# Optimization experiments

Measured on AMD Instinct MI355X. Metric: run time of the kernel, lower is better.

The kernel has to match this reference:

```python
"""Hybrid decoder layer with parallel head groups (Hymba-style integration).

One layer (DEPTH = 1) over the residual stream x: (BATCH, SEQ, D_MODEL) float32.
  h   = RMSNorm(x)
  P   = h @ w_in            single combined input projection, columns partitioned into
        [NSA q | NSA k/v for compressed, selected, window branches | NSA branch gates | gMLP u,v]
  A   = native sparse attention head group (16 query heads, 4 KV groups, ALiBi, QK-norm)
  Bm  = chunked gMLP spatial-gating head group (8 channel groups, causal 128x128 mixing per group)
  x   = x + concat(A, Bm) @ w_out
  x   = x + ConvFFN(RMSNorm(x))   gated MLP with causal depthwise conv (width 3) before the activation
Output: (BATCH, SEQ, D_MODEL).
"""
import numpy as np
import jax
import jax.numpy as jnp
from jax import lax

D_MODEL = 2048
BATCH = 4
SEQ = 4096
DEPTH = 1

D_MIX = D_MODEL
NSA_HEADS = 16
NSA_KV_GROUPS = 4
NSA_REP = NSA_HEADS // NSA_KV_GROUPS
HEAD_DIM = 64
NSA_WIDTH = NSA_HEADS * HEAD_DIM
GMLP_WIDTH = D_MIX - NSA_WIDTH
GMLP_GROUPS = 8
GMLP_GROUP_DIM = GMLP_WIDTH // GMLP_GROUPS
GMLP_CHUNK = 128
CMP_BLOCK = 32
CMP_STRIDE = 16
CMP_HIDDEN = 256
SEL_BLOCK = 64
SEL_TOPK = 16
WINDOW = 512
Q_BLOCK = 128
N_BRANCH = 3
Q_COLS = NSA_WIDTH
KV_COLS = NSA_KV_GROUPS * HEAD_DIM
GATE_COLS = NSA_HEADS * N_BRANCH
IN_COLS = Q_COLS + 6 * KV_COLS + GATE_COLS + 2 * GMLP_WIDTH
D_FF = 5632
CONV_WIDTH = 3
NORM_EPS = 1e-6
LN_EPS = 1e-5
NEG_BIG = -1e30
SEL_BIG = 1e9


def _rms_norm(x, w):
    xf = x.astype(jnp.float32)
    y = xf * lax.rsqrt(jnp.mean(xf * xf, axis=-1, keepdims=True) + NORM_EPS)
    return (y * w.astype(jnp.float32)).astype(x.dtype)


def _layer_norm(x, w, b):
    xf = x.astype(jnp.float32)
    mu = jnp.mean(xf, axis=-1, keepdims=True)
    var = jnp.mean(jnp.square(xf - mu), axis=-1, keepdims=True)
    y = (xf - mu) * lax.rsqrt(var + LN_EPS)
    return (y * w.astype(jnp.float32) + b.astype(jnp.float32)).astype(x.dtype)


def _masked_softmax(s, mask):
    s = jnp.where(mask, s, NEG_BIG)
    m = jnp.max(s, axis=-1, keepdims=True)
    e = jnp.where(mask, jnp.exp(s - m), 0.0)
    return e / jnp.maximum(jnp.sum(e, axis=-1, keepdims=True), 1e-30)


def _alibi_slopes(n):
    return np.power(2.0, -8.0 * np.arange(1, n + 1) / n).astype(np.float32)


def _cmp_sel_overlap(n_cmp, n_sel):
    start = np.arange(n_cmp)[:, None] * CMP_STRIDE
    s0 = np.arange(n_sel)[None, :] * SEL_BLOCK
    return ((start < s0 + SEL_BLOCK) & (start + CMP_BLOCK > s0)).astype(np.float32)


def _compress(raw, idx, pos, w1, w2):
    blk = raw[:, idx] + pos[None, None, :, None, :]
    b, n, l, g, d = blk.shape
    blk = blk.transpose(0, 3, 1, 2, 4).reshape(b, g, n, l * d)
    return jax.nn.gelu(blk @ w1) @ w2


def _nsa(q, kc_raw, vc_raw, ks, vs, kw, vw, gate_logits, q_norm_w, k_norm_w, cmp_pos, cmp_w1, cmp_w2):
    B, T, _ = q.shape
    G, R, Dh = NSA_KV_GROUPS, NSA_REP, HEAD_DIM
    n_cmp = (T - CMP_BLOCK) // CMP_STRIDE + 1
    n_sel = T // SEL_BLOCK
    k_sel = min(SEL_TOPK, n_sel)
    n_qb = T // Q_BLOCK

    q = _rms_norm(q.reshape(B, T, NSA_HEADS, Dh), q_norm_w) * (Dh ** -0.5)
    q = q.reshape(B, T, G, R, Dh).transpose(0, 2, 3, 1, 4)
    gates = jax.nn.sigmoid(gate_logits.astype(jnp.float32))
    gates = gates.reshape(B, T, G, R, N_BRANCH).transpose(0, 2, 3, 1, 4)

    def kv_heads(a):
        return a.reshape(B, T, G, Dh)

    idx_c = np.arange(n_cmp)[:, None] * CMP_STRIDE + np.arange(CMP_BLOCK)[None, :]
    kc = _rms_norm(_compress(kv_heads(kc_raw), idx_c, cmp_pos[0], cmp_w1[0], cmp_w2[0]), k_norm_w[0])
    vc = _compress(kv_heads(vc_raw), idx_c, cmp_pos[1], cmp_w1[1], cmp_w2[1])
    cmp_end = jnp.asarray(idx_c[:, -1].astype(np.int32))
    cmp_center = jnp.asarray(idx_c.mean(axis=1).astype(np.float32))
    overlap = jnp.asarray(_cmp_sel_overlap(n_cmp, n_sel))

    ks = _rms_norm(kv_heads(ks), k_norm_w[1]).transpose(0, 2, 1, 3).reshape(B, G, n_sel, SEL_BLOCK, Dh)
    vs = kv_heads(vs).transpose(0, 2, 1, 3).reshape(B, G, n_sel, SEL_BLOCK, Dh)

    pad = ((0, 0), (0, 0), (WINDOW, 0), (0, 0))
    kw = jnp.pad(_rms_norm(kv_heads(kw), k_norm_w[2]).transpose(0, 2, 1, 3), pad)
    vw = jnp.pad(kv_heads(vw).transpose(0, 2, 1, 3), pad)

    slopes = jnp.asarray(_alibi_slopes(NSA_HEADS).reshape(G, R))[None, :, :, None, None]
    b_idx = jnp.arange(B)[:, None, None, None]
    g_idx = jnp.arange(G)[None, :, None, None]
    sel_off = jnp.arange(SEL_BLOCK, dtype=jnp.int32)
    win_off = jnp.arange(WINDOW + Q_BLOCK, dtype=jnp.int32)
    blk_ids = jnp.arange(n_sel, dtype=jnp.int32)

    def attend_block(qb):
        q0 = qb * Q_BLOCK
        qblk = lax.dynamic_slice_in_dim(q, q0, Q_BLOCK, axis=3)
        gblk = lax.dynamic_slice_in_dim(gates, q0, Q_BLOCK, axis=3)
        t = q0 + jnp.arange(Q_BLOCK, dtype=jnp.int32)
        tf = t.astype(jnp.float32)

        s_c = jnp.einsum('bgrqd,bgnd->bgrqn', qblk, kc).astype(jnp.float32)
        s_c = s_c - slopes * (tf[:, None] - cmp_center[None, :])
        p_c = _masked_softmax(s_c, cmp_end[None, :] <= t[:, None])
        o_c = jnp.einsum('bgrqn,bgnd->bgrqd', p_c.astype(vc.dtype), vc)

        imp = jnp.einsum('bgrqn,nj->bgqj', p_c, overlap)
        cur = t[:, None] // SEL_BLOCK
        valid = blk_ids[None, :] <= cur
        forced = (blk_ids[None, :] == 0) | (blk_ids[None, :] == cur) | (blk_ids[None, :] == cur - 1)
        score = jnp.where(valid, jnp.where(forced, SEL_BIG, imp), -SEL_BIG)
        top_val, top_idx = lax.top_k(score, k_sel)
        kg = ks[b_idx, g_idx, top_idx]
        vg = vs[b_idx, g_idx, top_idx]
        pos = top_idx[..., None] * SEL_BLOCK + sel_off
        m_s = (top_val > -0.5 * SEL_BIG)[..., None] & (pos <= t[:, None, None])
        s_s = jnp.einsum('bgrqd,bgqkld->bgrqkl', qblk, kg).astype(jnp.float32)
        s_s = s_s - slopes[..., None] * (tf[:, None, None] - pos.astype(jnp.float32))[:, :, None]
        n_keys = k_sel * SEL_BLOCK
        p_s = _masked_softmax(s_s.reshape(B, G, R, Q_BLOCK, n_keys),
                              m_s.reshape(B, G, 1, Q_BLOCK, n_keys)).reshape(s_s.shape)
        o_s = jnp.einsum('bgrqkl,bgqkld->bgrqd', p_s.astype(vg.dtype), vg)

        kwb = lax.dynamic_slice_in_dim(kw, q0, WINDOW + Q_BLOCK, axis=2)
        vwb = lax.dynamic_slice_in_dim(vw, q0, WINDOW + Q_BLOCK, axis=2)
        posw = q0 - WINDOW + win_off
        dist = t[:, None] - posw[None, :]
        m_w = (posw[None, :] >= 0) & (dist >= 0) & (dist < WINDOW)
        s_w = jnp.einsum('bgrqd,bgkd->bgrqk', qblk, kwb).astype(jnp.float32)
        s_w = s_w - slopes * dist.astype(jnp.float32)
        p_w = _masked_softmax(s_w, m_w)
        o_w = jnp.einsum('bgrqk,bgkd->bgrqd', p_w.astype(vwb.dtype), vwb)

        o = gblk[..., 0:1] * o_c + gblk[..., 1:2] * o_s + gblk[..., 2:3] * o_w
        return o.astype(q.dtype)

    out = lax.map(attend_block, jnp.arange(n_qb, dtype=jnp.int32))
    return out.transpose(1, 0, 4, 2, 3, 5).reshape(B, T, NSA_WIDTH)


def _spatial_gating(z, ln_w, ln_b, sw, sb):
    B, T, _ = z.shape
    u, v = jnp.split(jax.nn.gelu(z), 2, axis=-1)
    v = _layer_norm(v, ln_w, ln_b)
    v = v.reshape(B, T // GMLP_CHUNK, GMLP_CHUNK, GMLP_GROUPS, GMLP_GROUP_DIM)
    causal = jnp.tril(jnp.ones((GMLP_CHUNK, GMLP_CHUNK), dtype=bool))
    w = jnp.where(causal[None], sw, jnp.zeros_like(sw))
    v_mix = jnp.einsum('gts,bnsgc->bntgc', w, v) + sb.T[None, None, :, :, None]
    return u * v_mix.reshape(B, T, GMLP_WIDTH)


def _conv_ffn(x, w_up, conv_w, conv_b, w_down):
    h = x @ w_up
    T = h.shape[1]
    hp = jnp.pad(h, ((0, 0), (CONV_WIDTH - 1, 0), (0, 0)))
    h = conv_b + sum(conv_w[k] * hp[:, k:k + T] for k in range(CONV_WIDTH))
    gate, up = jnp.split(h, 2, axis=-1)
    return (jax.nn.silu(gate) * up) @ w_down


def setup_inputs(seed: int = 0) -> dict:
    key = jax.random.key(seed)
    ks = jax.random.split(key, 18)
    f32 = jnp.float32
    nrm = lambda k, shape, s: jax.random.normal(k, shape, f32) * s
    return {
        "x": nrm(ks[0], (BATCH, SEQ, D_MODEL), 1.0),
        "attn_norm_w": 1.0 + nrm(ks[1], (D_MODEL,), 0.02),
        "w_in": nrm(ks[2], (D_MODEL, IN_COLS), D_MODEL ** -0.5),
        "q_norm_w": 1.0 + nrm(ks[3], (HEAD_DIM,), 0.02),
        "k_norm_w": 1.0 + nrm(ks[4], (N_BRANCH, HEAD_DIM), 0.02),
        "cmp_pos": nrm(ks[5], (2, CMP_BLOCK, HEAD_DIM), 0.1),
        "cmp_w1": nrm(ks[6], (2, CMP_BLOCK * HEAD_DIM, CMP_HIDDEN), (CMP_BLOCK * HEAD_DIM) ** -0.5),
        "cmp_w2": nrm(ks[7], (2, CMP_HIDDEN, HEAD_DIM), CMP_HIDDEN ** -0.5),
        "gmlp_ln_w": 1.0 + nrm(ks[8], (GMLP_WIDTH,), 0.02),
        "gmlp_ln_b": nrm(ks[9], (GMLP_WIDTH,), 0.02),
        "spatial_w": nrm(ks[10], (GMLP_GROUPS, GMLP_CHUNK, GMLP_CHUNK), 0.5 * GMLP_CHUNK ** -0.5),
        "spatial_b": 1.0 + nrm(ks[11], (GMLP_GROUPS, GMLP_CHUNK), 0.1),
        "w_out": nrm(ks[12], (D_MIX, D_MODEL), D_MIX ** -0.5),
        "ffn_norm_w": 1.0 + nrm(ks[13], (D_MODEL,), 0.02),
        "w_up": nrm(ks[14], (D_MODEL, 2 * D_FF), D_MODEL ** -0.5),
        "conv_w": nrm(ks[15], (CONV_WIDTH, 2 * D_FF), CONV_WIDTH ** -0.5),
        "conv_b": nrm(ks[16], (2 * D_FF,), 0.02),
        "w_down": nrm(ks[17], (D_FF, D_MODEL), D_FF ** -0.5),
    }


def reference(x, attn_norm_w, w_in, q_norm_w, k_norm_w, cmp_pos, cmp_w1, cmp_w2, gmlp_ln_w, gmlp_ln_b,
              spatial_w, spatial_b, w_out, ffn_norm_w, w_up, conv_w, conv_b, w_down):
    splits = [int(c) for c in np.cumsum([Q_COLS] + [KV_COLS] * 6 + [GATE_COLS])]
    for _ in range(DEPTH):
        h = _rms_norm(x, attn_norm_w)
        proj = h @ w_in
        q, kc, vc, ksl, vsl, kwn, vwn, gl, z = jnp.split(proj, splits, axis=-1)
        a = _nsa(q, kc, vc, ksl, vsl, kwn, vwn, gl, q_norm_w, k_norm_w, cmp_pos, cmp_w1, cmp_w2)
        b = _spatial_gating(z, gmlp_ln_w, gmlp_ln_b, spatial_w, spatial_b)
        x = x + jnp.concatenate([a, b], axis=-1) @ w_out
        x = x + _conv_ffn(_rms_norm(x, ffn_norm_w), w_up, conv_w, conv_b, w_down)
    return x
```

## Files before the change

kernel.hip:

```cpp
#include <hip/hip_runtime.h>
#include <cstdio>
#include <cstdint>

constexpr int D_MODEL = 2048, BATCH = 4, SEQ = 4096, MTOK = BATCH * SEQ;
constexpr int IN_COLS = 4656, NPROJ = 4864;
constexpr int D_FF = 5632, N_UP = 2 * D_FF;
constexpr int NBG = 16;
constexpr size_t KVSZ = (size_t)NBG * SEQ * 64;
constexpr float LOG2E = 1.4426950408889634f;

constexpr size_t MiB = 1u << 20;
constexpr size_t WS_CTL = 0;
constexpr size_t WS_WIN = 1 * MiB, WS_WOUT = 20 * MiB, WS_WUP = 28 * MiB, WS_WDOWN = 72 * MiB, WS_W1C = 94 * MiB;
constexpr size_t WS_SMALL = 96 * MiB;
constexpr size_t SM_BIASP = 0, SM_BIAS1 = 65536, SM_R2 = 131072, SM_W2T = 196608  , SM_SWB = 262144  , SM_RINV = 524288  , SM_INVW = 589824  ;
constexpr size_t WS_XN = 97 * MiB;
constexpr size_t WS_Q = 161 * MiB;
constexpr size_t WS_KV6 = 193 * MiB;
constexpr size_t WS_U = 241 * MiB, WS_GV = 273 * MiB;
constexpr size_t WS_GATES = 305 * MiB;
constexpr size_t WS_VSTAT = 308 * MiB;
constexpr size_t WS_KC = 310 * MiB, WS_VC = 310 * MiB + 524288;
constexpr size_t WS_HC = 311 * MiB;
constexpr size_t WS_AB = 315 * MiB;
constexpr size_t WS_SSQ = 379 * MiB;
constexpr size_t WS_G = 161 * MiB;
constexpr size_t WS_HID = 381 * MiB;
constexpr size_t WS_HLAST = 381 * MiB, WS_FIRST = 388 * MiB;
constexpr size_t WS_END = 469 * MiB;

#define LAS __attribute__((address_space(3)))
typedef unsigned short bf16_t;
typedef unsigned u32x4_t __attribute__((ext_vector_type(4)));
typedef unsigned u32x2_t __attribute__((ext_vector_type(2)));
typedef float f32x4_t __attribute__((ext_vector_type(4)));

__device__ __forceinline__ float bf2f(unsigned short h) { return __uint_as_float(((unsigned)h) << 16); }
__device__ __forceinline__ unsigned f2bf(float f) { unsigned u = __float_as_uint(f); return (u + 0x7fffu + ((u >> 16) & 1u)) >> 16; }
__device__ __forceinline__ unsigned pk2(float lo, float hi) { return f2bf(lo) | (f2bf(hi) << 16); }
__device__ __forceinline__ float gelu_tanh(float x) {
    const float u = 0.7978845608028654f * (x + 0.044715f * x * x * x);
    const float e = __builtin_amdgcn_exp2f(-2.8853900817779268f * u);
    return x * __builtin_amdgcn_rcpf(1.0f + e);
}
__device__ __forceinline__ float sigmoidf_(float x) { return __builtin_amdgcn_rcpf(1.0f + __builtin_amdgcn_exp2f(-LOG2E * x)); }
__device__ __forceinline__ float wave_sum(float v) {
#pragma unroll
    for (int o = 1; o < 64; o <<= 1) v += __shfl_xor(v, o);
    return v;
}
__device__ __forceinline__ void unpack8(u32x4_t r, float (&f)[8]) {
    f[0] = __uint_as_float(r.x << 16); f[1] = __uint_as_float(r.x & 0xffff0000u);
    f[2] = __uint_as_float(r.y << 16); f[3] = __uint_as_float(r.y & 0xffff0000u);
    f[4] = __uint_as_float(r.z << 16); f[5] = __uint_as_float(r.z & 0xffff0000u);
    f[6] = __uint_as_float(r.w << 16); f[7] = __uint_as_float(r.w & 0xffff0000u);
}

__device__ __forceinline__ int fresh_lane() { unsigned z_ = 0u; asm volatile("" : "+v"(z_)); return (int)__builtin_amdgcn_mbcnt_hi(~0u, __builtin_amdgcn_mbcnt_lo(~0u, z_)); }
__device__ __forceinline__ int fresh_tid(int wave_s) { return wave_s * 64 + fresh_lane(); }
namespace pg8 {
#define PG8_LAS __attribute__((address_space(3)))
typedef unsigned short bf16_t;
typedef short bf16x8 __attribute__((ext_vector_type(8)));
typedef float f32x4 __attribute__((ext_vector_type(4)));
typedef unsigned u32x4 __attribute__((ext_vector_type(4)));
constexpr int BM = 256, BK = 64, HALF = 128, HTB = HALF * BK * 2  , STAGE_BYTES = 8 * HTB, NXCD = 8, WGM = 8;

__host__ __device__ __forceinline__ int lds_byte(int r, int c) { const int st = (r >> 4) * 2 + (c >> 5), rr = r & 15, cc = c & 31, ob = rr * 64 + cc * 2; return st * 1024 + (ob ^ (((ob >> 9) & 1) << 5)); }
__host__ __device__ __forceinline__ void stage_rc(int b, int& R, int& C) { const int st = b / 1024, sb = b % 1024, swz = sb ^ (((sb >> 9) & 1) << 5); R = (st >> 1) * 16 + swz / 64; C = (st & 1) * 32 + (swz % 64) / 2; }
__host__ __device__ __forceinline__ int perm32(int rho) { const int n = rho >> 4, i = rho & 15; return 8 * (i >> 2) + 4 * n + (i & 3); }

struct Unit { int pm, pn; };
struct Gemm { const bf16_t* A; const bf16_t* Bt; int M, N, K, lda; };

struct StaticOrder {
    int nM, nN, nwg, G, c;
    __host__ __device__ void init(int M, int N, int G_, int c_) { nM = M / BM; nN = N / BM; nwg = nM * nN; G = G_; c = c_; }
    __host__ __device__ bool next(int i, Unit& u) const {
        const long L = (long)i * G + c; if (L >= nwg) return false;
        int wgid = (int)L; { const int q = nwg / NXCD, r = nwg % NXCD, xcd = wgid % NXCD, off = wgid / NXCD; wgid = (xcd < r ? xcd * (q + 1) : r * (q + 1) + (xcd - r) * q) + off; }
        const int nig = WGM * nN, gid = wgid / nig, fm = gid * WGM, gsz = (nM - fm) < WGM ? (nM - fm) : WGM;
        u.pm = fm + ((wgid % nig) % gsz); u.pn = (wgid % nig) / gsz; return true;
    }
    __device__ __forceinline__ void a_ready(const Unit&) const {}
    __device__ __forceinline__ void done(const Unit&) const {}
};

__device__ __forceinline__ unsigned cvt_pk_bf16(float lo, float hi) { unsigned r; asm volatile("v_cvt_pk_bf16_f32 %0, %1, %2" : "=v"(r) : "v"(lo), "v"(hi)); return r; }

struct EpiProj {
    static constexpr bool PERM = true, AFTER_DRAIN = false, PERMA = false;
    bf16_t* Q; bf16_t* KV6; bf16_t* U; bf16_t* GV; float* GATES; float* VSTAT; const float* q_norm_w; const float* k_norm_w;
    __device__ __forceinline__ void operator()(const f32x4 (&acc)[2][2][4][2], const Unit& u, int wr, int wc, int fr, int fq) const {
        const int pn = u.pn, row0 = u.pm * BM + wr * 64 + fr;
        if (pn < 10) {
            const bool normed = (pn < 4) || pn == 6 || pn == 8;
            const float* w = pn < 4 ? q_norm_w : (k_norm_w + (pn == 6 ? 64 : 128));
            const float sc = pn < 4 ? 0.125f * LOG2E : 1.0f;
            f32x4 wv[2][2];
#pragma unroll
            for (int bj = 0; bj < 2; ++bj)
#pragma unroll
                for (int n = 0; n < 2; ++n) wv[bj][n] = normed ? (*(const f32x4*)(w + 32 * bj + 8 * fq + 4 * n)) * sc : (f32x4){1.f, 1.f, 1.f, 1.f};
#pragma unroll
            for (int ai = 0; ai < 2; ++ai)
#pragma unroll
                for (int m = 0; m < 4; ++m) {
                    const int row = row0 + ai * HALF + m * 16;
                    float r = 1.f;
                    if (normed) {
                        float ss = 0.f;
#pragma unroll
                        for (int bj = 0; bj < 2; ++bj)
#pragma unroll
                            for (int n = 0; n < 2; ++n) { const f32x4 x = acc[ai][bj][m][n]; ss += (x[0] * x[0] + x[1] * x[1]) + (x[2] * x[2] + x[3] * x[3]); }
                        ss += __shfl_xor(ss, 16); ss += __shfl_xor(ss, 32);
                        r = __builtin_amdgcn_rsqf(ss * (1.0f / 64.0f) + 1e-6f);
                    }
                    bf16_t* dst;
                    if (pn < 4) dst = Q + (size_t)row * 1024 + pn * 256 + wc * 64 + 8 * fq;
                    else { const int b = row >> 12, t = row & 4095; dst = KV6 + (size_t)(pn - 4) * KVSZ + ((size_t)((b * 4 + wc) * 4096 + t)) * 64 + 8 * fq; }
#pragma unroll
                    for (int bj = 0; bj < 2; ++bj) {
                        const f32x4 v0 = acc[ai][bj][m][0] * r * wv[bj][0], v1 = acc[ai][bj][m][1] * r * wv[bj][1];
                        u32x4 o; o.x = cvt_pk_bf16(v0[0], v0[1]); o.y = cvt_pk_bf16(v0[2], v0[3]); o.z = cvt_pk_bf16(v1[0], v1[1]); o.w = cvt_pk_bf16(v1[2], v1[3]);
                        *(u32x4*)(dst + 32 * bj) = o;
                    }
                }
        } else if (pn < 18) {
            const bool isv = pn >= 14; const int ct = isv ? pn - 14 : pn - 10;
            bf16_t* base = (isv ? GV : U) + ct * 256 + wc * 64 + 8 * fq;
#pragma unroll
            for (int ai = 0; ai < 2; ++ai)
#pragma unroll
                for (int m = 0; m < 4; ++m) {
                    const int row = row0 + ai * HALF + m * 16; float s1 = 0.f, s2 = 0.f;
#pragma unroll
                    for (int bj = 0; bj < 2; ++bj) {
                        f32x4 v0 = acc[ai][bj][m][0], v1 = acc[ai][bj][m][1];
#pragma unroll
                        for (int e = 0; e < 4; ++e) { v0[e] = gelu_tanh(v0[e]); v1[e] = gelu_tanh(v1[e]); s1 += v0[e] + v1[e]; s2 += v0[e] * v0[e] + v1[e] * v1[e]; }
                        u32x4 o; o.x = cvt_pk_bf16(v0[0], v0[1]); o.y = cvt_pk_bf16(v0[2], v0[3]); o.z = cvt_pk_bf16(v1[0], v1[1]); o.w = cvt_pk_bf16(v1[2], v1[3]);
                        *(u32x4*)(base + (size_t)row * 1024 + 32 * bj) = o;
                    }
                    if (isv) {
                        s1 += __shfl_xor(s1, 16); s1 += __shfl_xor(s1, 32); s2 += __shfl_xor(s2, 16); s2 += __shfl_xor(s2, 32);
                        if (fq == 0) { float* p = VSTAT + ((size_t)row * 16 + ct * 4 + wc) * 2; p[0] = s1; p[1] = s2; }
                    }
                }
        } else {
            if (wc == 0) {
#pragma unroll
                for (int ai = 0; ai < 2; ++ai)
#pragma unroll
                    for (int m = 0; m < 4; ++m) {
                        const int row = row0 + ai * HALF + m * 16;
#pragma unroll
                        for (int bj = 0; bj < 2; ++bj)
#pragma unroll
                            for (int n = 0; n < 2; ++n) {
                                const int L = 32 * bj + 8 * fq + 4 * n;
                                if (L < 48) { f32x4 v = acc[ai][bj][m][n]; f32x4 o; o[0] = sigmoidf_(v[0]); o[1] = sigmoidf_(v[1]); o[2] = sigmoidf_(v[2]); o[3] = sigmoidf_(v[3]); *(f32x4*)(GATES + (size_t)row * 48 + L) = o; }
                            }
                    }
            }
        }
    }
};
struct EpiCmp {
    static constexpr bool PERM = true, AFTER_DRAIN = false, PERMA = false;
    bf16_t* HC; const float* bias1;
    __device__ __forceinline__ void operator()(const f32x4 (&acc)[2][2][4][2], const Unit& u, int wr, int wc, int fr, int fq) const {
        const int row0 = u.pm * BM + wr * 64 + fr, col0 = wc * 32 + 8 * fq;
        f32x4 bv[2][2];
#pragma unroll
        for (int bj = 0; bj < 2; ++bj)
#pragma unroll
            for (int n = 0; n < 2; ++n) bv[bj][n] = *(const f32x4*)(bias1 + u.pn * 256 + col0 + bj * HALF + 4 * n);
#pragma unroll
        for (int ai = 0; ai < 2; ++ai)
#pragma unroll
            for (int m = 0; m < 4; ++m) { bf16_t* rowp = HC + (size_t)(row0 + ai * HALF + m * 16) * 256 + col0;
#pragma unroll
                for (int bj = 0; bj < 2; ++bj) { f32x4 v0 = acc[ai][bj][m][0] + bv[bj][0], v1 = acc[ai][bj][m][1] + bv[bj][1];
#pragma unroll
                    for (int e = 0; e < 4; ++e) { v0[e] = gelu_tanh(v0[e]); v1[e] = gelu_tanh(v1[e]); }
                    u32x4 o; o.x = cvt_pk_bf16(v0[0], v0[1]); o.y = cvt_pk_bf16(v0[2], v0[3]); o.z = cvt_pk_bf16(v1[0], v1[1]); o.w = cvt_pk_bf16(v1[2], v1[3]);
                    *(u32x4*)(rowp + bj * HALF) = o; } }
    }
};
struct CmpOrder {
    int c, G;
    __device__ bool next(int i, Unit& u) const { const int L = i * G + c; if (L >= 32) return false; u.pm = L; u.pn = L >> 4; return true; }
    __device__ __forceinline__ void a_ready(const Unit&) const {}
    __device__ __forceinline__ void done(const Unit&) const {}
};
struct EpiRes1 {
    static constexpr bool PERM = true, AFTER_DRAIN = false, PERMA = false;
    const float* RINV; const float* INVW; bf16_t* X1b; float* SSQ;
    __device__ __forceinline__ void operator()(const f32x4 (&acc)[2][2][4][2], const Unit& u, int wr, int wc, int fr, int fq) const {
        const int row0 = u.pm * BM + wr * 64 + fr, col0 = u.pn * BM + wc * 32 + 8 * fq;
        f32x4 iw[2][2];
#pragma unroll
        for (int bj = 0; bj < 2; ++bj)
#pragma unroll
            for (int n = 0; n < 2; ++n) iw[bj][n] = *(const f32x4*)(INVW + col0 + bj * HALF + n * 4);
#pragma unroll
        for (int ai = 0; ai < 2; ++ai) {
            u32x4 xin[4][2]; float ri[4];
#pragma unroll
            for (int m = 0; m < 4; ++m) { ri[m] = RINV[row0 + ai * HALF + m * 16];
#pragma unroll
                for (int bj = 0; bj < 2; ++bj) xin[m][bj] = *(const u32x4*)(X1b + (size_t)(row0 + ai * HALF + m * 16) * D_MODEL + col0 + bj * HALF); }
            __builtin_amdgcn_sched_barrier(0);
#pragma unroll
            for (int m = 0; m < 4; ++m) { const int row = row0 + ai * HALF + m * 16; const size_t off = (size_t)row * D_MODEL + col0; float ss = 0.f;
#pragma unroll
                for (int bj = 0; bj < 2; ++bj) { const u32x4 w_ = xin[m][bj];
                    f32x4 x0, x1; x0[0] = __uint_as_float(w_.x << 16); x0[1] = __uint_as_float(w_.x & 0xffff0000u); x0[2] = __uint_as_float(w_.y << 16); x0[3] = __uint_as_float(w_.y & 0xffff0000u);
                    x1[0] = __uint_as_float(w_.z << 16); x1[1] = __uint_as_float(w_.z & 0xffff0000u); x1[2] = __uint_as_float(w_.w << 16); x1[3] = __uint_as_float(w_.w & 0xffff0000u);
                    const f32x4 v0 = x0 * ri[m] * iw[bj][0] + acc[ai][bj][m][0], v1 = x1 * ri[m] * iw[bj][1] + acc[ai][bj][m][1];
                    ss += ((v0[0] * v0[0] + v0[1] * v0[1]) + (v0[2] * v0[2] + v0[3] * v0[3])) + ((v1[0] * v1[0] + v1[1] * v1[1]) + (v1[2] * v1[2] + v1[3] * v1[3]));
                    u32x4 w; w.x = cvt_pk_bf16(v0[0], v0[1]); w.y = cvt_pk_bf16(v0[2], v0[3]); w.z = cvt_pk_bf16(v1[0], v1[1]); w.w = cvt_pk_bf16(v1[2], v1[3]); *(u32x4*)(X1b + off + bj * HALF) = w; }
                ss += __shfl_xor(ss, 16); ss += __shfl_xor(ss, 32);
                if (fq == 0) SSQ[(size_t)row * 32 + u.pn * 4 + wc] = ss; }
            __builtin_amdgcn_sched_barrier(0);
        }
    }
};
struct EpiUpV1 {
    static constexpr bool PERM = true, AFTER_DRAIN = false, PERMA = false;
    bf16_t* HID; const float* R2;
    __device__ __forceinline__ void operator()(const f32x4 (&acc)[2][2][4][2], const Unit& u, int wr, int wc, int fr, int fq) const {
        const int row0 = u.pm * BM + wr * 64 + fr, col0 = u.pn * BM + wc * 32 + 8 * fq;
#pragma unroll
        for (int ai = 0; ai < 2; ++ai)
#pragma unroll
            for (int m = 0; m < 4; ++m) { const int row = row0 + ai * HALF + m * 16; const float r = R2[row]; bf16_t* rowp = HID + (size_t)row * N_UP + col0;
#pragma unroll
                for (int bj = 0; bj < 2; ++bj) { const f32x4 v0 = acc[ai][bj][m][0] * r, v1 = acc[ai][bj][m][1] * r;
                    u32x4 o; o.x = cvt_pk_bf16(v0[0], v0[1]); o.y = cvt_pk_bf16(v0[2], v0[3]); o.z = cvt_pk_bf16(v1[0], v1[1]); o.w = cvt_pk_bf16(v1[2], v1[3]);
                    *(u32x4*)(rowp + bj * HALF) = o; } }
    }
};
struct EpiDown {
    static constexpr bool PERM = true, AFTER_DRAIN = false, PERMA = false;
    float* out; const bf16_t* X1b;
    __device__ __forceinline__ void operator()(const f32x4 (&acc)[2][2][4][2], const Unit& u, int wr, int wc, int fr, int fq) const {
        const int row0 = u.pm * BM + wr * 64 + fr, col0 = u.pn * BM + wc * 32 + 8 * fq;
#pragma unroll
        for (int ai = 0; ai < 2; ++ai) {
            u32x4 xin[4][2];
#pragma unroll
            for (int m = 0; m < 4; ++m)
#pragma unroll
                for (int bj = 0; bj < 2; ++bj) xin[m][bj] = *(const u32x4*)(X1b + (size_t)(row0 + ai * HALF + m * 16) * D_MODEL + col0 + bj * HALF);
            __builtin_amdgcn_sched_barrier(0);
#pragma unroll
            for (int m = 0; m < 4; ++m) { const size_t off = (size_t)(row0 + ai * HALF + m * 16) * D_MODEL + col0;
#pragma unroll
                for (int bj = 0; bj < 2; ++bj) { const u32x4 w = xin[m][bj];
                    f32x4 v0, v1; v0[0] = __uint_as_float(w.x << 16); v0[1] = __uint_as_float(w.x & 0xffff0000u); v0[2] = __uint_as_float(w.y << 16); v0[3] = __uint_as_float(w.y & 0xffff0000u);
                    v1[0] = __uint_as_float(w.z << 16); v1[1] = __uint_as_float(w.z & 0xffff0000u); v1[2] = __uint_as_float(w.w << 16); v1[3] = __uint_as_float(w.w & 0xffff0000u);
                    *(f32x4*)(out + off + bj * HALF) = v0 + acc[ai][bj][m][0]; *(f32x4*)(out + off + bj * HALF + 4) = v1 + acc[ai][bj][m][1]; } }
            __builtin_amdgcn_sched_barrier(0);
        }
    }
};
__device__ __forceinline__ unsigned f2bf_(float f) { unsigned u = __float_as_uint(f); return (u + 0x7fffu + ((u >> 16) & 1u)) >> 16; }
typedef float f32x2 __attribute__((ext_vector_type(2)));
struct EpiUpConv {
    static constexpr bool PERM = true, AFTER_DRAIN = false, PERMA = true;
    bf16_t* G; const float* R2; const float* cw; const float* cb; float* HLAST; float* FIRST; PG8_LAS unsigned char* xlds;
    __device__ __forceinline__ void prefetch(const Unit& u, int par, const int wave_s) const {
        const int lane_ = fresh_lane();
        PG8_LAS float* Wl = (PG8_LAS float*)xlds + (par ? 3344 : 2048);
#pragma unroll
        for (int i2 = 0; i2 < 2; ++i2) { const int i = wave_s * 64 + lane_ + 512 * i2, k = i >> 8, p = i & 255, c = (p < 128 ? 0 : D_FF - 128) + u.pn * 128 + p;
            const float* src = k < 3 ? cw + (unsigned)(k * N_UP + c) : cb + (unsigned)c;
            __builtin_amdgcn_global_load_lds((const unsigned*)src, (PG8_LAS unsigned*)(Wl + wave_s * 64 + 512 * i2), 4, 0, 0); }
        if (wave_s < 4) __builtin_amdgcn_global_load_lds((const unsigned*)(R2 + u.pm * BM + wave_s * 64 + lane_), (PG8_LAS unsigned*)(Wl + 1024 + wave_s * 64), 4, 0, 0);
    }
    __device__ __forceinline__ void run(const f32x4 (&acc)[2][2][4][2], const Unit& u, const Unit& nxt, const bool has_next, const int par, int wr, int wc, const int wave_s) const {
        unsigned z_ = 0u; asm volatile("" : "+v"(z_));
        const int lane_ = (int)__builtin_amdgcn_mbcnt_hi(~0u, __builtin_amdgcn_mbcnt_lo(~0u, z_)); const int fr = lane_ & 15, fq = lane_ >> 4;
        const int row0 = u.pm * BM + wr * 64 + 4 * fr;
        PG8_LAS float* X = (PG8_LAS float*)xlds;
        PG8_LAS float* Wl = X + (par ? 3344 : 2048);
        PG8_LAS float* R2L = Wl + 1024;
        const unsigned tile = (unsigned)(u.pm * (N_UP / 256) + u.pn);
        asm volatile("s_waitcnt vmcnt(8)" ::: "memory"); __builtin_amdgcn_s_barrier(); asm volatile("" ::: "memory");
        if (has_next) prefetch(nxt, par ^ 1, wave_s);
        if (fr == 15) {
#pragma unroll
            for (int ai = 0; ai < 2; ++ai) { const int sg = 2 * ai + wr; const float r2a = R2L[ai * HALF + wr * 64 + 62], r2b = R2L[ai * HALF + wr * 64 + 63];
#pragma unroll
                for (int mm = 0; mm < 2; ++mm)
#pragma unroll
                for (int bj = 0; bj < 2; ++bj)
#pragma unroll
                    for (int n = 0; n < 2; ++n) { const f32x4 h = acc[ai][bj][2 + mm][n] * (mm ? r2b : r2a);
                        *(PG8_LAS f32x4*)(X + ((sg * 4 + wc) * 2 + mm) * 64 + bj * 32 + 8 * fq + 4 * n) = h;
                        if (ai == 1 && wr == 1) *(f32x4*)(HLAST + (unsigned)((tile * 2 + mm) * 256 + bj * HALF + wc * 32 + 8 * fq + 4 * n)) = h; } }
        }
        asm volatile("s_waitcnt lgkmcnt(0)" ::: "memory"); __builtin_amdgcn_s_barrier(); asm volatile("" ::: "memory");
        const int cbase = u.pn * 128 + wc * 32 + 8 * fq;
        const bool seq_start = (u.pm & 15) == 0;
#pragma unroll
        for (int ai = 0; ai < 2; ++ai) {
            const int sg = 2 * ai + wr;
            const f32x4 rs = *(PG8_LAS const f32x4*)(R2L + ai * HALF + wr * 64 + 4 * fr);
            const bool defer = (ai == 0) && (wr == 0) && !seq_start && (fr == 0);
            unsigned pk[2][4][2];
#pragma unroll
            for (int n = 0; n < 2; ++n) {
#pragma unroll
                for (int e2 = 0; e2 < 2; ++e2) {
                    asm volatile("" ::: "memory"); __builtin_amdgcn_sched_barrier(0);
                    PG8_LAS const f32x2* wp = (PG8_LAS const f32x2*)(Wl + wc * 32 + 8 * fq + 4 * n + 2 * e2);
                    const f32x2 wg0 = wp[0], wg1 = wp[128], wg2 = wp[256], bg = wp[384], wu0 = wp[64], wu1 = wp[192], wu2 = wp[320], bu = wp[448];
                    f32x2 hg1 = {0.f, 0.f}, hg2 = {0.f, 0.f}, hu1 = {0.f, 0.f}, hu2 = {0.f, 0.f};
                    if (ai == 1 || wr == 1) { PG8_LAS const f32x2* xp = (PG8_LAS const f32x2*)(X + (((sg - 1) * 4 + wc) * 2) * 64 + 8 * fq + 4 * n + 2 * e2); hg2 = xp[0]; hg1 = xp[32]; hu2 = xp[16]; hu1 = xp[48]; }
                    f32x2 vg[4], vu[4], cg[4], cu[4];
#pragma unroll
                    for (int m = 0; m < 4; ++m) { const f32x2 r2 = {rs[m], rs[m]};
                        vg[m] = (f32x2){acc[ai][0][m][n][2 * e2], acc[ai][0][m][n][2 * e2 + 1]} * r2; vu[m] = (f32x2){acc[ai][1][m][n][2 * e2], acc[ai][1][m][n][2 * e2 + 1]} * r2; }
#define EPI_SHR1(old_, v_) (f32x2){__uint_as_float(__builtin_amdgcn_update_dpp(__float_as_uint((old_).x), __float_as_uint((v_).x), 0x111, 0xf, 0xf, false)), __uint_as_float(__builtin_amdgcn_update_dpp(__float_as_uint((old_).y), __float_as_uint((v_).y), 0x111, 0xf, 0xf, false))}
                    const f32x2 pg1 = EPI_SHR1(hg1, vg[3]), pg2 = EPI_SHR1(hg2, vg[2]), pu1 = EPI_SHR1(hu1, vu[3]), pu2 = EPI_SHR1(hu2, vu[2]);
#undef EPI_SHR1
                    cg[0] = bg + wg0 * pg2 + wg1 * pg1 + wg2 * vg[0]; cu[0] = bu + wu0 * pu2 + wu1 * pu1 + wu2 * vu[0];
                    cg[1] = bg + wg0 * pg1 + wg1 * vg[0] + wg2 * vg[1]; cu[1] = bu + wu0 * pu1 + wu1 * vu[0] + wu2 * vu[1];
                    cg[2] = bg + wg0 * vg[0] + wg1 * vg[1] + wg2 * vg[2]; cu[2] = bu + wu0 * vu[0] + wu1 * vu[1] + wu2 * vu[2];
                    cg[3] = bg + wg0 * vg[1] + wg1 * vg[2] + wg2 * vg[3]; cu[3] = bu + wu0 * vu[1] + wu1 * vu[2] + wu2 * vu[3];
                    if (defer) {
#pragma unroll
                        for (int m = 0; m < 2; ++m) { float* fp = FIRST + (unsigned)((tile * 2 + m) * 256 + wc * 32 + 8 * fq + 4 * n + 2 * e2); *(f32x2*)fp = cg[m]; *(f32x2*)(fp + HALF) = cu[m]; }
                    }
#pragma unroll
                    for (int m = 0; m < 4; ++m) {
                        const f32x2 t = cg[m] * (f32x2){-LOG2E, -LOG2E};
                        f32x2 sg_ = {__builtin_amdgcn_exp2f(t.x), __builtin_amdgcn_exp2f(t.y)};
                        sg_ = sg_ + (f32x2){1.0f, 1.0f};
                        const f32x2 rc = {__builtin_amdgcn_rcpf(sg_.x), __builtin_amdgcn_rcpf(sg_.y)};
                        const f32x2 gv = cg[m] * rc * cu[m];
                        pk[n][m][e2] = cvt_pk_bf16(gv.x, gv.y);
                    }
                }
            }
#pragma unroll
            for (int m = 0; m < 4; ++m)
                if (!(m < 2 && defer)) { u32x4 o; o.x = pk[0][m][0]; o.y = pk[0][m][1]; o.z = pk[1][m][0]; o.w = pk[1][m][1]; *(u32x4*)(G + (unsigned)((row0 + ai * HALF + m) * D_FF + cbase)) = o; }
        }
    }
};
template <class Epi, class Sched, bool ALIGN_EPI = false, bool SP2 = false>
__device__ __forceinline__ void gemm_phase(PG8_LAS unsigned char* lds, const Gemm g, const Sched& S, const Epi& E, const int wave_s) {
    const int tid = fresh_tid(wave_s), wid = wave_s, lane = tid & 63,
          wr = wid >> 2, wc = wid & 3, fr = lane & 15, fq = lane >> 4;
    const int K = g.K, nt = K / BK;
    unsigned voffA[2], voffB[2];
#pragma unroll
    for (int i = 0; i < 2; ++i) { int R, C; stage_rc(tid * 16 + i * 8192, R, C); const int Rb = Epi::PERM ? ((R & ~31) + perm32(R & 31)) : R;
        const int Ra = Epi::PERMA ? ((R & ~63) + 4 * (R & 15) + ((R >> 4) & 3)) : R;
        voffA[i] = (unsigned)(Ra * g.lda + C) * 2u; voffB[i] = (unsigned)(Rb * K + C) * 2u; }
    const size_t kstep = (size_t)(BK * 2);
    const size_t hstepA = (size_t)HALF * g.lda * 2, hstepB = (size_t)HALF * K * 2;
    const size_t tstepA = 2 * hstepA, tstepB = 2 * hstepB;
    const unsigned ldsw = (unsigned)wid * 1024u;
    const int aoff = lds_byte(wr * 64 + fr, fq * 8), boff = lds_byte(wc * 32 + fr, fq * 8);
#define PG8_SA(b, h) (((b) * 2 + (h)) * HTB)
#define PG8_SB(b, h) ((4 + (b) * 2 + (h)) * HTB)
#define PG8_STAGE(bufoff, gbase, voff) do { _Pragma("unroll") for (int _i = 0; _i < 2; ++_i) \
        __builtin_amdgcn_global_load_lds((const unsigned*)((const char*)(gbase) + (voff)[_i]), (PG8_LAS unsigned*)(lds + (bufoff) + ldsw + _i * 8192), 16, 0, 0); } while (0)
#define PG8_LDA(dst, b, h) do { _Pragma("unroll") for (int m = 0; m < 4; ++m) _Pragma("unroll") for (int k = 0; k < 2; ++k) dst[m][k] = *(const PG8_LAS bf16x8*)(lds + PG8_SA(b, h) + aoff + m * 2048 + k * 1024); } while (0)
#define PG8_LDB(dst, b, h) do { _Pragma("unroll") for (int n = 0; n < 2; ++n) _Pragma("unroll") for (int k = 0; k < 2; ++k) dst[n][k] = *(const PG8_LAS bf16x8*)(lds + PG8_SB(b, h) + boff + n * 2048 + k * 1024); } while (0)
#define PG8_MMA(ai, bj, At, Bt) do { __builtin_amdgcn_s_setprio(1); _Pragma("unroll") for (int m = 0; m < 4; ++m) _Pragma("unroll") for (int n = 0; n < 2; ++n) _Pragma("unroll") for (int k = 0; k < 2; ++k) \
        acc[ai][bj][m][n] = __builtin_amdgcn_mfma_f32_16x16x32_bf16(Bt[n][k], At[m][k], acc[ai][bj][m][n], 0, 0, 0); __builtin_amdgcn_s_setprio(0); } while (0)
#define PG8_WAIT_V(n) asm volatile("s_waitcnt vmcnt(" #n ")" ::: "memory")
#define PG8_WAIT_L(n) asm volatile("s_waitcnt lgkmcnt(" #n ")" ::: "memory")
#define PG8_BAR __builtin_amdgcn_s_barrier()
#define PG8_SCHED __builtin_amdgcn_sched_barrier(0)
    Unit cur, nxt; int ui = 0;
    if (!S.next(0, cur)) return;
    f32x4 acc[2][2][4][2];
#pragma unroll
    for (int a = 0; a < 2; ++a)
#pragma unroll
        for (int b = 0; b < 2; ++b)
#pragma unroll
            for (int m = 0; m < 4; ++m)
#pragma unroll
                for (int n = 0; n < 2; ++n) acc[a][b][m][n] = (f32x4){0.f, 0.f, 0.f, 0.f};
    bf16x8 At[4][2], B0[2][2], B1[2][2];
    const char* cA = (const char*)g.A + (size_t)cur.pm * tstepA; const char* cB = (const char*)g.Bt + (size_t)cur.pn * tstepB;
    S.a_ready(cur);
    if constexpr (Epi::PERMA) E.prefetch(cur, 0, wave_s);
    if constexpr (SP2) {
        PG8_STAGE(PG8_SB(0, 0), cB, voffB); PG8_STAGE(PG8_SB(0, 1), cB + hstepB, voffB); PG8_STAGE(PG8_SA(0, 0), cA, voffA); PG8_STAGE(PG8_SA(0, 1), cA + hstepA, voffA);
        if (wr == 1) PG8_BAR;
        PG8_WAIT_V(2); PG8_BAR;
        PG8_STAGE(PG8_SB(1, 0), cB + kstep, voffB); PG8_STAGE(PG8_SA(1, 0), cA + kstep, voffA); PG8_STAGE(PG8_SB(1, 1), cB + hstepB + kstep, voffB);
        PG8_WAIT_V(6); PG8_BAR;
    } else {
        PG8_STAGE(PG8_SB(0, 0), cB, voffB); PG8_STAGE(PG8_SA(0, 0), cA, voffA); PG8_STAGE(PG8_SB(0, 1), cB + hstepB, voffB); PG8_STAGE(PG8_SA(0, 1), cA + hstepA, voffA);
        if (wr == 1) PG8_BAR;
        PG8_WAIT_V(4); PG8_BAR;
        PG8_STAGE(PG8_SB(1, 0), cB + kstep, voffB); PG8_STAGE(PG8_SA(1, 0), cA + kstep, voffA); PG8_STAGE(PG8_SB(1, 1), cB + hstepB + kstep, voffB);
        PG8_WAIT_V(6); PG8_BAR;
    }
    for (;;) {
        const bool has_next = S.next(ui + 1, nxt);
        const char* nA = has_next ? (const char*)g.A + (size_t)nxt.pm * tstepA : cA; const char* nB = has_next ? (const char*)g.Bt + (size_t)nxt.pn * tstepB : cB;
        for (int t = 0; t < nt; t += 2) {
            const bool last = (t == nt - 2);
            const char* a1 = cA + (size_t)(t + 1) * kstep;
            const char* a2 = last ? nA : cA + (size_t)(t + 2) * kstep; const char* b2 = last ? nB : cB + (size_t)(t + 2) * kstep;
            const char* a3 = a2 + kstep; const char* b3 = b2 + kstep;
            if (last && has_next) S.a_ready(nxt);
            if constexpr (SP2) {
            PG8_LDB(B0, 0, 0); PG8_LDB(B1, 0, 1); PG8_SCHED; PG8_LDA(At, 0, 0); PG8_STAGE(PG8_SA(1, 1), a1 + hstepA, voffA);
            PG8_WAIT_V(8); PG8_WAIT_L(0); PG8_BAR; PG8_MMA(0, 0, At, B0); PG8_MMA(0, 1, At, B1); PG8_BAR; PG8_SCHED;
            PG8_LDA(At, 0, 1); PG8_STAGE(PG8_SB(0, 0), b2, voffB); PG8_STAGE(PG8_SB(0, 1), b2 + hstepB, voffB); PG8_STAGE(PG8_SA(0, 0), a2, voffA);
            PG8_WAIT_V(8); PG8_WAIT_L(0); PG8_BAR; PG8_MMA(1, 0, At, B0); PG8_MMA(1, 1, At, B1); PG8_BAR; PG8_SCHED;
            PG8_LDB(B0, 1, 0); PG8_LDB(B1, 1, 1); PG8_SCHED; PG8_LDA(At, 1, 0); PG8_STAGE(PG8_SA(0, 1), a2 + hstepA, voffA);
            PG8_WAIT_V(8); PG8_WAIT_L(0); PG8_BAR; PG8_MMA(0, 0, At, B0); PG8_MMA(0, 1, At, B1); PG8_BAR; PG8_SCHED;
            PG8_LDA(At, 1, 1); PG8_STAGE(PG8_SB(1, 0), b3, voffB); PG8_STAGE(PG8_SB(1, 1), b3 + hstepB, voffB); PG8_STAGE(PG8_SA(1, 0), a3, voffA);
            PG8_WAIT_V(8); PG8_WAIT_L(0); PG8_BAR; PG8_MMA(1, 0, At, B0); PG8_MMA(1, 1, At, B1); PG8_BAR; PG8_SCHED;
            } else {
            PG8_LDB(B0, 0, 0); PG8_SCHED; PG8_LDA(At, 0, 0); PG8_STAGE(PG8_SA(1, 1), a1 + hstepA, voffA);
            PG8_WAIT_L(8); PG8_BAR; PG8_WAIT_L(0); PG8_MMA(0, 0, At, B0); PG8_BAR; PG8_SCHED;
            PG8_LDB(B1, 0, 1); PG8_STAGE(PG8_SB(0, 0), b2, voffB);
            PG8_BAR; PG8_WAIT_L(0); PG8_MMA(0, 1, At, B1); PG8_BAR;
            PG8_LDA(At, 0, 1); PG8_STAGE(PG8_SA(0, 0), a2, voffA);
            PG8_BAR; PG8_WAIT_L(0); PG8_MMA(1, 0, At, B0); PG8_BAR; PG8_SCHED;
            PG8_STAGE(PG8_SB(0, 1), b2 + hstepB, voffB);
            PG8_WAIT_V(6); PG8_BAR; PG8_MMA(1, 1, At, B1); PG8_BAR;
            PG8_LDB(B0, 1, 0); PG8_SCHED; PG8_LDA(At, 1, 0); PG8_STAGE(PG8_SA(0, 1), a2 + hstepA, voffA);
            PG8_WAIT_L(8); PG8_BAR; PG8_WAIT_L(0); PG8_MMA(0, 0, At, B0); PG8_BAR; PG8_SCHED;
            PG8_LDB(B1, 1, 1); PG8_STAGE(PG8_SB(1, 0), b3, voffB);
            PG8_BAR; PG8_WAIT_L(0); PG8_MMA(0, 1, At, B1); PG8_BAR;
            PG8_LDA(At, 1, 1); PG8_STAGE(PG8_SA(1, 0), a3, voffA);
            PG8_BAR; PG8_WAIT_L(0); PG8_MMA(1, 0, At, B0); PG8_BAR; PG8_SCHED;
            PG8_STAGE(PG8_SB(1, 1), b3 + hstepB, voffB);
            PG8_WAIT_V(6); PG8_BAR; PG8_MMA(1, 1, At, B1); PG8_BAR;
            }
        }
        if constexpr (ALIGN_EPI) { if (wr == 0) PG8_BAR; }
        if constexpr (Epi::PERMA) { E.run(acc, cur, nxt, has_next, ui & 1, wr, wc, wave_s); S.done(cur); }
        else if constexpr (!Epi::AFTER_DRAIN) { E(acc, cur, wr, wc, fr, fq); S.done(cur); }
        if (!has_next) break;
#pragma unroll
        for (int a = 0; a < 2; ++a)
#pragma unroll
            for (int b = 0; b < 2; ++b)
#pragma unroll
                for (int m = 0; m < 4; ++m)
#pragma unroll
                    for (int n = 0; n < 2; ++n) acc[a][b][m][n] = (f32x4){0.f, 0.f, 0.f, 0.f};
        cur = nxt; cA = nA; cB = nB; ++ui;
        if constexpr (ALIGN_EPI) { if (wr == 1) PG8_BAR; }
    }
    PG8_WAIT_V(0);
    if constexpr (!ALIGN_EPI) { if (wr == 0) PG8_BAR; }
    PG8_BAR;
    if constexpr (Epi::AFTER_DRAIN) { E.fused(acc, cur, wr, wc, fr, fq, lds, wid, lane); S.done(cur); }
#undef PG8_SA
#undef PG8_SB
#undef PG8_STAGE
#undef PG8_LDA
#undef PG8_LDB
#undef PG8_MMA
#undef PG8_WAIT_V
#undef PG8_WAIT_L
#undef PG8_BAR
#undef PG8_SCHED
}
}
constexpr int NWAVES = 8;
template <class RowMap>
__device__ __forceinline__ void transpose_item(const float* __restrict__ W, int K, int N, bf16_t* WT, const float* __restrict__ kscale, RowMap rm, LAS float* scr, int item, int lane) {
    const int nblk = (N + 31) / 32, kb = item / nblk, nb = item % nblk, k0 = 64 * kb, n0 = 32 * nb;
    const int nr = n0 + (lane & 31);
    float v[32];
#pragma unroll
    for (int i = 0; i < 32; ++i) { const int kk = 2 * i + (lane >> 5); v[i] = (nr < N) ? __builtin_nontemporal_load(W + (size_t)(k0 + kk) * N + nr) : 0.f; }
    if (kscale) {
#pragma unroll
        for (int i = 0; i < 32; ++i) v[i] *= kscale[k0 + 2 * i + (lane >> 5)];
    }
#pragma unroll
    for (int i = 0; i < 32; ++i) scr[(2 * i + (lane >> 5)) * 33 + (lane & 31)] = v[i];
    asm volatile("s_waitcnt lgkmcnt(0)" ::: "memory");
    const int c = lane & 7;
#pragma unroll
    for (int j = 0; j < 4; ++j) { const int nl = (lane >> 3) + 8 * j, n = n0 + nl;
        if (n < N) { const LAS float* s = scr + (8 * c) * 33 + nl;
            u32x4_t o; o.x = pk2(s[0 * 33], s[1 * 33]); o.y = pk2(s[2 * 33], s[3 * 33]); o.z = pk2(s[4 * 33], s[5 * 33]); o.w = pk2(s[6 * 33], s[7 * 33]);
            *(u32x4_t*)(WT + (size_t)rm(n) * K + k0 + 8 * c) = o; } }
    asm volatile("s_waitcnt lgkmcnt(0)" ::: "memory");
}
struct RmIdent { __device__ __forceinline__ int operator()(int n) const { return n; } };
struct RmWin {
    __device__ __forceinline__ int operator()(int c) const {
        const int nc = c < 2560 ? c : (c < 2608 ? 4608 + (c - 2560) : 2560 + (c - 2608));
        const int tile = nc >> 8, L = nc & 255, wc = L >> 6, bj = (L >> 5) & 1, j = L & 31;
        return tile * 256 + 128 * bj + 32 * wc + j;
    }
};
struct RmWup {
    __device__ __forceinline__ int operator()(int c) const { const int up = c >= D_FF, cc = up ? c - D_FF : c; return (cc >> 7) * 256 + up * 128 + (cc & 127); }
};

struct Ptrs {
    const float* in[18]; float* out; unsigned char* ws;
};

__device__ __forceinline__ void p0_prologue(const Ptrs& P, LAS unsigned char* lds, int vcu, int G, const int wave) {
    const int lane = fresh_lane();
    LAS float* scr = (LAS float*)(lds + wave * 16384);
    const int gw = vcu * NWAVES + wave, NGW = G * NWAVES;
    unsigned char* ws = P.ws;
    bf16_t* WinT = (bf16_t*)(ws + WS_WIN); bf16_t* WoutT = (bf16_t*)(ws + WS_WOUT); bf16_t* WupT = (bf16_t*)(ws + WS_WUP); bf16_t* WdownT = (bf16_t*)(ws + WS_WDOWN); bf16_t* W1cT = (bf16_t*)(ws + WS_W1C);
    const float* x = P.in[0]; const float* attn_norm_w = P.in[1]; const float* w_in = P.in[2]; const float* cmp_pos = P.in[5]; const float* cmp_w1 = P.in[6];
    const float* w_out = P.in[12]; const float* ffn_norm_w = P.in[13]; const float* w_up = P.in[14]; const float* w_down = P.in[17];
    constexpr int I_IN = 32 * 146, I_W1 = 32 * 8, I_W2 = 4 * 2;
    constexpr int NITEMS = I_IN + 2 * I_W1 + 2 * I_W2;
    (void)w_out; (void)w_up; (void)w_down; (void)ffn_norm_w; (void)WoutT; (void)WupT; (void)WdownT;
    for (int it = gw; it < NITEMS; it += NGW) {
        int r = it;
        if (r < I_IN) { transpose_item(w_in, 2048, IN_COLS, WinT, nullptr, RmWin(), scr, r, lane); continue; } r -= I_IN;
        if (r < I_W1) { transpose_item(cmp_w1, 2048, 256, W1cT, nullptr, RmIdent(), scr, r, lane); continue; } r -= I_W1;
        if (r < I_W1) { transpose_item(cmp_w1 + (size_t)2048 * 256, 2048, 256, W1cT + (size_t)256 * 2048, nullptr, RmIdent(), scr, r, lane); continue; } r -= I_W1;
        { const int kv = r >= I_W2 ? 1 : 0; transpose_item(P.in[7] + (size_t)kv * 256 * 64, 256, 64, (bf16_t*)(ws + WS_SMALL + SM_W2T) + (size_t)kv * 64 * 256, nullptr, RmIdent(), scr, r - kv * I_W2, lane); }
    }
    for (int i = gw * 64 + lane; i < 8 * 16384; i += NGW * 64) { const int t = (i >> 7) & 127, sx = i & 127; ((bf16_t*)(ws + WS_SMALL + SM_SWB))[i] = (bf16_t)(sx <= t ? f2bf(P.in[10][i]) : 0u); }
    for (int p = gw; p < 256; p += NGW) {
        const int L = 64 * ((p >> 5) & 3) + 32 * (p >> 7) + (p & 31);
        if (L >= 48) { u32x4_t z = {0u, 0u, 0u, 0u}; u32x4_t* d = (u32x4_t*)(WinT + (size_t)(18 * 256 + p) * 2048);
#pragma unroll
            for (int j = 0; j < 4; ++j) d[lane + 64 * j] = z; }
    }
    bf16_t* XN = (bf16_t*)(ws + WS_XN);
    for (int m = gw; m < MTOK; m += 2 * NGW) {
        const int m2 = m + NGW;
        const f32x4_t* xr = (const f32x4_t*)(x + (size_t)m * D_MODEL) + lane;
        const f32x4_t* xr2 = (const f32x4_t*)(x + (size_t)(m2 < MTOK ? m2 : m) * D_MODEL) + lane;
        f32x4_t v[8], v2[8]; float s = 0.f, s2 = 0.f;
#pragma unroll
        for (int j = 0; j < 8; ++j) { v[j] = __builtin_nontemporal_load(xr + 64 * j); v2[j] = __builtin_nontemporal_load(xr2 + 64 * j); }
#pragma unroll
        for (int j = 0; j < 8; ++j) { s += (v[j][0] * v[j][0] + v[j][1] * v[j][1]) + (v[j][2] * v[j][2] + v[j][3] * v[j][3]); s2 += (v2[j][0] * v2[j][0] + v2[j][1] * v2[j][1]) + (v2[j][2] * v2[j][2] + v2[j][3] * v2[j][3]); }
        const float ms1 = wave_sum(s) * (1.0f / D_MODEL) + 1e-6f, ms2 = wave_sum(s2) * (1.0f / D_MODEL) + 1e-6f;
        const float r = __builtin_amdgcn_rsqf(ms1), r2 = __builtin_amdgcn_rsqf(ms2);
        if (lane == 0) { float* rinv = (float*)(ws + WS_SMALL + SM_RINV); rinv[m] = ms1 * r; if (m2 < MTOK) rinv[m2] = ms2 * r2; }
        u32x2_t* o8 = (u32x2_t*)(XN + (size_t)m * D_MODEL) + lane; u32x2_t* o82 = (u32x2_t*)(XN + (size_t)m2 * D_MODEL) + lane;
#pragma unroll
        for (int j = 0; j < 8; ++j) { const f32x4_t w = ((const f32x4_t*)attn_norm_w)[lane + 64 * j];
            u32x2_t o; o.x = pk2(v[j][0] * r * w[0], v[j][1] * r * w[1]); o.y = pk2(v[j][2] * r * w[2], v[j][3] * r * w[3]); o8[64 * j] = o;
            if (m2 < MTOK) { u32x2_t q; q.x = pk2(v2[j][0] * r2 * w[0], v2[j][1] * r2 * w[1]); q.y = pk2(v2[j][2] * r2 * w[2], v2[j][3] * r2 * w[3]); o82[64 * j] = q; } }
    }
    for (int i = gw * 64 + lane; i < D_MODEL; i += NGW * 64) ((float*)(ws + WS_SMALL + SM_INVW))[i] = 1.0f / attn_norm_w[i];
    float* BIASP = (float*)(ws + WS_SMALL + SM_BIASP);
    for (int it = gw; it < 64; it += NGW) {
        const int kv = it >> 5, kc = it & 31; f32x4_t a = {0.f, 0.f, 0.f, 0.f};
        const float* pp = cmp_pos + kv * 2048 + kc * 64; const float* w1 = cmp_w1 + ((size_t)kv * 2048 + kc * 64) * 256;
        for (int k = 0; k < 64; ++k) { const f32x4_t w = ((const f32x4_t*)(w1 + (size_t)k * 256))[lane]; a += w * pp[k]; }
        ((f32x4_t*)(BIASP + (size_t)it * 256))[lane] = a;
    }
}

__device__ __forceinline__ void bias1_stage(unsigned char* ws, int idx  ) {
    const float* BIASP = (const float*)(ws + WS_SMALL + SM_BIASP); float* BIAS1 = (float*)(ws + WS_SMALL + SM_BIAS1);
    const int kv = idx >> 8, j = idx & 255; float s = 0.f;
    for (int kc = 0; kc < 32; ++kc) s += BIASP[(size_t)(kv * 32 + kc) * 256 + j];
    BIAS1[idx] = s;
}
__device__ __forceinline__ void cmp2_row(const Ptrs& P, int R, int lane) {
    unsigned char* ws = P.ws; const bf16_t* HC = (const bf16_t*)(ws + WS_HC);
    const int kv = R >> 12, rr = R & 4095, n = rr & 255;
    bf16_t* dst = (bf16_t*)(ws + (kv ? WS_VC : WS_KC)) + (size_t)rr * 64 + lane;
    if (n == 255) { *dst = 0; return; }
    const float* w2 = P.in[7] + (size_t)kv * 256 * 64;
    const u32x2_t hr = *(const u32x2_t*)(HC + (size_t)R * 256 + 4 * lane);
    float h[4] = {__uint_as_float(hr.x << 16), __uint_as_float(hr.x & 0xffff0000u), __uint_as_float(hr.y << 16), __uint_as_float(hr.y & 0xffff0000u)};
    float o = 0.f;
    for (int jj = 0; jj < 64; ++jj) {
#pragma unroll
        for (int i = 0; i < 4; ++i) o += __shfl(h[i], jj) * w2[(size_t)(4 * jj + i) * 64 + lane];
    }
    if (kv == 0) { const float ss = wave_sum(o * o); o *= __builtin_amdgcn_rsqf(ss * (1.0f / 64.0f) + 1e-6f) * P.in[4][lane]; }
    *dst = (bf16_t)f2bf(o);
}

__device__ __forceinline__ void gmlp_unit_v1(const Ptrs& P, LAS unsigned char* lds, int unit, const int wave_s) {
    unsigned char* ws = P.ws; const int tid = fresh_tid(wave_s);
    const int g = unit & 7, chunk = (unit >> 3) & 31, b = unit >> 8; const int m0 = b * SEQ + chunk * 128;
    LAS float* vn = (LAS float*)lds; LAS float* Wl = (LAS float*)(lds + 65536); LAS float* st = (LAS float*)(lds + 131072);
    const bf16_t* GV = (const bf16_t*)(ws + WS_GV); const bf16_t* U = (const bf16_t*)(ws + WS_U); const float* VSTAT = (const float*)(ws + WS_VSTAT);
    bf16_t* AB = (bf16_t*)(ws + WS_AB);
    const float* ln_w = P.in[8]; const float* ln_b = P.in[9]; const float* sw = P.in[10]; const float* sb = P.in[11];
    if (tid < 128) { const float* p = VSTAT + (size_t)(m0 + tid) * 32; float s1 = 0.f, s2 = 0.f;
#pragma unroll
        for (int i = 0; i < 16; ++i) { s1 += p[2 * i]; s2 += p[2 * i + 1]; }
        const float mean = s1 * (1.0f / 1024.0f); float var = s2 * (1.0f / 1024.0f) - mean * mean; var = var < 0.f ? 0.f : var;
        st[2 * tid] = mean; st[2 * tid + 1] = __builtin_amdgcn_rsqf(var + 1e-5f); }
    for (int i = 0; i < 32; ++i) { const int idx = tid + 512 * i, t = idx >> 7, s = idx & 127; Wl[idx] = (s <= t) ? sw[(size_t)g * 16384 + idx] : 0.f; }
    __syncthreads();
#pragma unroll
    for (int i = 0; i < 4; ++i) { const int idx = tid + 512 * i, s = idx >> 4, c8 = idx & 15;
        const u32x4_t raw = *(const u32x4_t*)(GV + (size_t)(m0 + s) * 1024 + g * 128 + 8 * c8); float f[8]; unpack8(raw, f);
        const float mean = st[2 * s], rstd = st[2 * s + 1];
#pragma unroll
        for (int e = 0; e < 8; ++e) { const int c = g * 128 + 8 * c8 + e; vn[s * 128 + 8 * c8 + e] = (f[e] - mean) * rstd * ln_w[c] + ln_b[c]; } }
    __syncthreads();
    const int c = tid & 127, tq = tid >> 7;
    for (int i = 0; i < 8; ++i) {
        const int t0 = 4 * (tq + 4 * i); float a0 = 0.f, a1 = 0.f, a2 = 0.f, a3 = 0.f;
        for (int s4 = 0; s4 <= t0; s4 += 4) {
            const f32x4_t w0 = *(const LAS f32x4_t*)(Wl + (t0 + 0) * 128 + s4), w1 = *(const LAS f32x4_t*)(Wl + (t0 + 1) * 128 + s4), w2 = *(const LAS f32x4_t*)(Wl + (t0 + 2) * 128 + s4), w3 = *(const LAS f32x4_t*)(Wl + (t0 + 3) * 128 + s4);
#pragma unroll
            for (int k = 0; k < 4; ++k) { const float v = vn[(s4 + k) * 128 + c]; a0 += w0[k] * v; a1 += w1[k] * v; a2 += w2[k] * v; a3 += w3[k] * v; }
        }
        const float av[4] = {a0, a1, a2, a3};
#pragma unroll
        for (int k = 0; k < 4; ++k) { const int t = t0 + k; const size_t row = (size_t)(m0 + t);
            const float uu = bf2f(U[row * 1024 + g * 128 + c]); AB[row * 2048 + 1024 + g * 128 + c] = (bf16_t)f2bf(uu * (av[k] + sb[g * 128 + t])); }
    }
    __syncthreads();
}

__device__ __forceinline__ void conv_item(const Ptrs& P, int b, int idx) {
    const int t = idx / 704, c8 = idx % 704, c0 = 8 * c8, j = c0 >> 7, i0 = c0 & 127;
    const bf16_t* HID = (const bf16_t*)(P.ws + WS_HID); const float* cw = P.in[15]; const float* cb = P.in[16];
    float gt[8], up[8];
#pragma unroll
    for (int e = 0; e < 8; ++e) { gt[e] = cb[c0 + e]; up[e] = cb[D_FF + c0 + e]; }
#pragma unroll
    for (int k = 0; k < 3; ++k) { const int tt = t - 2 + k; if (tt < 0) continue;
        float hg[8], hu[8]; unpack8(*(const u32x4_t*)(HID + (size_t)tt * N_UP + 256 * j + i0), hg); unpack8(*(const u32x4_t*)(HID + (size_t)tt * N_UP + 256 * j + 128 + i0), hu);
#pragma unroll
        for (int e = 0; e < 8; ++e) { gt[e] += cw[(size_t)k * N_UP + c0 + e] * hg[e]; up[e] += cw[(size_t)k * N_UP + D_FF + c0 + e] * hu[e]; } }
    float r[8];
#pragma unroll
    for (int e = 0; e < 8; ++e) r[e] = gt[e] * sigmoidf_(gt[e]) * up[e];
    u32x4_t o; o.x = pk2(r[0], r[1]); o.y = pk2(r[2], r[3]); o.z = pk2(r[4], r[5]); o.w = pk2(r[6], r[7]);
    *(u32x4_t*)((bf16_t*)(P.ws + WS_G) + ((size_t)b * SEQ + t) * D_FF + c0) = o;
}

constexpr int LW_CH = 32;
constexpr int LW_OUT = 32 * 64, LW_UP = 32 * 352, LW_DOWN = 88 * 64, LW_C_OUT = LW_OUT / LW_CH, LW_C_UP = LW_UP / LW_CH, LW_C_DOWN = LW_DOWN / LW_CH, LW_CHUNKS = LW_C_OUT + LW_C_UP + LW_C_DOWN;
static_assert(LW_OUT % LW_CH == 0 && LW_UP % LW_CH == 0 && LW_DOWN % LW_CH == 0, "late weight items per chunk");
template <class RowMap>
__device__ __forceinline__ void lw_load(float (&v)[32], const float* __restrict__ W, int N, int item, int lane) {
    const int nblk = N / 32, kb = item / nblk, nb = item % nblk;
    const float* p = W + (size_t)(64 * kb + (lane >> 5)) * N + 32 * nb + (lane & 31);
#pragma unroll
    for (int i = 0; i < 32; ++i) v[i] = __builtin_nontemporal_load(p + (size_t)(2 * i) * N);
}
template <class RowMap>
__device__ __forceinline__ void lw_store(const float (&v)[32], int K, int N, bf16_t* WT, const float* __restrict__ kscale, RowMap rm, LAS float* scr, int item, int lane) {
    const int nblk = N / 32, kb = item / nblk, nb = item % nblk, k0 = 64 * kb, n0 = 32 * nb;
    const int c = lane & 7;
    f32x4_t sc0 = {1.f, 1.f, 1.f, 1.f}, sc1 = sc0;
    if (kscale) { sc0 = *(const f32x4_t*)(kscale + k0 + 8 * c); sc1 = *(const f32x4_t*)(kscale + k0 + 8 * c + 4); }
#pragma unroll
    for (int i = 0; i < 32; ++i) scr[(2 * i + (lane >> 5)) * 33 + (lane & 31)] = v[i];
    asm volatile("s_waitcnt lgkmcnt(0)" ::: "memory");
#pragma unroll
    for (int j = 0; j < 4; ++j) { const int nl = (lane >> 3) + 8 * j; const LAS float* s = scr + (8 * c) * 33 + nl;
        u32x4_t o; o.x = pk2(s[0 * 33] * sc0[0], s[1 * 33] * sc0[1]); o.y = pk2(s[2 * 33] * sc0[2], s[3 * 33] * sc0[3]); o.z = pk2(s[4 * 33] * sc1[0], s[5 * 33] * sc1[1]); o.w = pk2(s[6 * 33] * sc1[2], s[7 * 33] * sc1[3]);
        *(u32x4_t*)(WT + (size_t)rm(n0 + nl) * K + k0 + 8 * c) = o; }
    asm volatile("s_waitcnt lgkmcnt(0)" ::: "memory");
}
template <class RowMap>
__device__ __forceinline__ void lw_run(const float* __restrict__ W, int K, int N, bf16_t* WT, const float* __restrict__ kscale, RowMap rm, LAS float* scr, int item0, int wave, int lane) {
    float va[32], vb[32];
    lw_load<RowMap>(va, W, N, item0 + wave, lane);
    lw_load<RowMap>(vb, W, N, item0 + wave + 8, lane);  lw_store(va, K, N, WT, kscale, rm, scr, item0 + wave, lane);
    lw_load<RowMap>(va, W, N, item0 + wave + 16, lane); lw_store(vb, K, N, WT, kscale, rm, scr, item0 + wave + 8, lane);
    lw_load<RowMap>(vb, W, N, item0 + wave + 24, lane); lw_store(va, K, N, WT, kscale, rm, scr, item0 + wave + 16, lane);
    lw_store(vb, K, N, WT, kscale, rm, scr, item0 + wave + 24, lane);
}
__device__ __forceinline__ void late_weight_chunk(const Ptrs& P, LAS unsigned char* lds, int chunk, const int wave) {
    const int lane = fresh_lane();
    LAS float* scr = (LAS float*)(lds + wave * 16384);
    unsigned char* ws = P.ws;
    if (chunk < LW_C_UP) lw_run(P.in[14], 2048, N_UP, (bf16_t*)(ws + WS_WUP), P.in[13], RmWup(), scr, chunk * LW_CH, wave, lane);
    else if (chunk < LW_C_UP + LW_C_DOWN) lw_run(P.in[17], D_FF, 2048, (bf16_t*)(ws + WS_WDOWN), nullptr, RmIdent(), scr, (chunk - LW_C_UP) * LW_CH, wave, lane);
    else lw_run(P.in[12], 2048, 2048, (bf16_t*)(ws + WS_WOUT), nullptr, RmIdent(), scr, (chunk - LW_C_UP - LW_C_DOWN) * LW_CH, wave, lane);
}

namespace nsa {
using bf16x8 = __attribute__((ext_vector_type(8))) short;
using s16x4 = __attribute__((ext_vector_type(4))) short;
using f32x16 = __attribute__((ext_vector_type(16))) float;
typedef float f32x2_t __attribute__((ext_vector_type(2))); typedef __bf16 bf16x2_t __attribute__((ext_vector_type(2)));
constexpr int L_K = 0, L_V = 16384, L_WSF = 32768, L_OST = 34816, L_IMP = 100352, L_MASK = 116736, L_WU = 117248, L_END = 117312;
constexpr int SLOTB = 8192;
constexpr float THR = 8.0f;
#define NSA_SBAR() __builtin_amdgcn_sched_barrier(0)
__device__ __forceinline__ int crow(int r, int hi) { return (r & 3) + 8 * (r >> 2) + 4 * hi; }
__device__ __forceinline__ void glds16(const void* gbase  , unsigned voff  , unsigned lds_dst) { unsigned keep;
    asm volatile("s_mov_b32 %0, m0\n\ts_mov_b32 m0, %3\n\ts_nop 0\n\tglobal_load_lds_dwordx4 %1, %2\n\ts_mov_b32 m0, %0" : "=&s"(keep) : "v"(voff), "s"(gbase), "s"(lds_dst) : "memory"); }
__device__ __forceinline__ unsigned cvtpk_s(float lo, float hi) { f32x2_t v = {lo, hi}; bf16x2_t b = __builtin_convertvector(v, bf16x2_t); return __builtin_bit_cast(unsigned, b); }
#define NSA_WAIT_BAR() asm volatile("s_waitcnt vmcnt(0) lgkmcnt(0)\n\ts_barrier" ::: "memory")

__device__ __forceinline__ void qkt(f32x16& p0, f32x16& p1, LAS const char* Kslot, const bf16x8 (&qr)[4], int r32, int hi) {
    LAS const char* kb = Kslot + hi * 1024 + r32 * 16;
#pragma unroll
    for (int d0 = 0; d0 < 4; ++d0) {
        const bf16x8 b0 = *(LAS const bf16x8*)(kb + d0 * 2048);
        const bf16x8 b1 = *(LAS const bf16x8*)(kb + d0 * 2048 + 512);
        p0 = __builtin_amdgcn_mfma_f32_32x32x16_bf16(b0, qr[d0], p0, 0, 0, 0); p1 = __builtin_amdgcn_mfma_f32_32x32x16_bf16(b1, qr[d0], p1, 0, 0, 0);
    }
}
struct VFrag { s16x4 lo[2][4], hi[2][4]; };
__device__ __forceinline__ void vload(VFrag& f, int vb) {
#pragma unroll
    for (int d0 = 0; d0 < 2; ++d0)
#pragma unroll
        for (int ks = 0; ks < 4; ++ks) {
            asm volatile("ds_read_b64_tr_b16 %0,%1 offset:%c2" : "=&v"(f.lo[d0][ks]) : "v"(vb), "i"(d0 * 4096 + ks * 1024) : "memory");
            asm volatile("ds_read_b64_tr_b16 %0,%1 offset:%c2" : "=&v"(f.hi[d0][ks]) : "v"(vb), "i"(d0 * 4096 + ks * 1024 + 512) : "memory"); }
}
__device__ __forceinline__ void pvmma(f32x16 (&o)[2], VFrag& f, bf16x8 pa0, bf16x8 pa1, bf16x8 pa2, bf16x8 pa3) {
    asm volatile("s_waitcnt lgkmcnt(0)" : "+v"(f.lo[0][0]), "+v"(f.lo[0][1]), "+v"(f.lo[0][2]), "+v"(f.lo[0][3]), "+v"(f.hi[0][0]), "+v"(f.hi[0][1]), "+v"(f.hi[0][2]), "+v"(f.hi[0][3]) :: "memory");
    asm volatile("" : "+v"(f.lo[1][0]), "+v"(f.lo[1][1]), "+v"(f.lo[1][2]), "+v"(f.lo[1][3]), "+v"(f.hi[1][0]), "+v"(f.hi[1][1]), "+v"(f.hi[1][2]), "+v"(f.hi[1][3]));
    NSA_SBAR();
#pragma unroll
    for (int d0 = 0; d0 < 2; ++d0) {
#define NSA_PK(k) (bf16x8){f.lo[d0][k][0], f.lo[d0][k][1], f.lo[d0][k][2], f.lo[d0][k][3], f.hi[d0][k][0], f.hi[d0][k][1], f.hi[d0][k][2], f.hi[d0][k][3]}
        o[d0] = __builtin_amdgcn_mfma_f32_32x32x16_bf16(pa0, NSA_PK(0), o[d0], 0, 0, 0);
        o[d0] = __builtin_amdgcn_mfma_f32_32x32x16_bf16(pa1, NSA_PK(1), o[d0], 0, 0, 0);
        o[d0] = __builtin_amdgcn_mfma_f32_32x32x16_bf16(pa2, NSA_PK(2), o[d0], 0, 0, 0);
        o[d0] = __builtin_amdgcn_mfma_f32_32x32x16_bf16(pa3, NSA_PK(3), o[d0], 0, 0, 0);
#undef NSA_PK
    }
}
__device__ __forceinline__ void pv(f32x16 (&o)[2], int vb, bf16x8 pa0, bf16x8 pa1, bf16x8 pa2, bf16x8 pa3) { VFrag f; vload(f, vb); pvmma(o, f, pa0, pa1, pa2, pa3); }
__device__ __forceinline__ float rowmax32(const f32x16& p0, const f32x16& p1) {
    float a = __builtin_fmaxf(p0[0], p1[0]);
#pragma unroll
    for (int r = 1; r < 16; ++r) a = __builtin_fmaxf(a, __builtin_fmaxf(p0[r], p1[r]));
    auto rr = __builtin_amdgcn_permlane32_swap(__float_as_uint(a), __float_as_uint(a), false, false);
    return __builtin_fmaxf(__uint_as_float(rr[0]), __uint_as_float(rr[1]));
}
struct State { float m, l; f32x16 o[2]; };
__device__ __forceinline__ void state_init(State& s) { s.m = -1e30f; s.l = 0.f; s.o[0] = f32x16{}; s.o[1] = f32x16{}; }

template <int BMUL, int MASK, bool LOADV>
__device__ __forceinline__ void tile_scores(f32x16& p0, f32x16& p1, LAS const char* Kslot, const bf16x8 (&qr)[4], const f32x16& bk, float c0, float b32, int lim, int r32, int hi, VFrag& vf, int vb) {
#pragma unroll
    for (int r = 0; r < 16; ++r) { const float b = (BMUL == 1) ? bk[r] + c0 : __builtin_fmaf(bk[r], (float)BMUL, c0); p0[r] = b; p1[r] = b + b32; }
    qkt(p0, p1, Kslot, qr, r32, hi);
    if (LOADV) vload(vf, vb);
    const int limh = lim - 4 * hi;
#pragma unroll
    for (int r = 0; r < 16; ++r) {
        const int kk = (r & 3) + 8 * (r >> 2);
        if (MASK == 1) { if (!(kk <= limh)) p0[r] = -INFINITY; if (!(kk + 32 <= limh)) p1[r] = -INFINITY; }
        if (MASK == 2) { if (!(kk > limh)) p0[r] = -INFINITY; if (!(kk + 32 > limh)) p1[r] = -INFINITY; }
        if (MASK == 3) { if (!(kk < limh)) p0[r] = -INFINITY; if (!(kk + 32 < limh)) p1[r] = -INFINITY; }
    }
}
__device__ __forceinline__ float tile_ref(const State& st, float rb0, bool rowlive) { return (st.m < -1e29f && rowlive) ? rb0 : st.m; }
__device__ __forceinline__ void tile_softmax_pv(State& st, f32x16& p0, f32x16& p1, float mref, VFrag& vf, LAS float* wsf, int r32, int hi) {
    float a0 = p0[0], a1 = p1[0];
#pragma unroll
    for (int r = 1; r < 16; ++r) { a0 = __builtin_fmaxf(a0, p0[r]); a1 = __builtin_fmaxf(a1, p1[r]); }
    float mx = __builtin_fmaxf(a0, a1);
    { auto rr = __builtin_amdgcn_permlane32_swap(__float_as_uint(mx), __float_as_uint(mx), false, false); mx = __builtin_fmaxf(__uint_as_float(rr[0]), __uint_as_float(rr[1])); }
    if (__any(mx > THR)) {
        const float dl = __builtin_fmaxf(mx, 0.f), alpha = __builtin_amdgcn_exp2f(-dl);
        mref += dl; st.l *= alpha;
        if (hi == 0) wsf[r32] = alpha;
        asm volatile("s_waitcnt lgkmcnt(0)" ::: "memory");
#pragma unroll
        for (int r = 0; r < 16; ++r) { const float a = wsf[crow(r, hi)]; st.o[0][r] *= a; st.o[1][r] *= a; p0[r] -= dl; p1[r] -= dl; }
    }
    st.m = mref;
    float ls = 0.f;
#pragma unroll
    for (int r = 0; r < 16; ++r) { p0[r] = __builtin_amdgcn_exp2f(p0[r]); p1[r] = __builtin_amdgcn_exp2f(p1[r]); ls += p0[r] + p1[r]; }
    st.l += ls;
    u32x4_t pw0, pw1, pw2, pw3;
    pw0 = (u32x4_t){cvtpk_s(p0[0], p0[1]), cvtpk_s(p0[2], p0[3]), cvtpk_s(p0[4], p0[5]), cvtpk_s(p0[6], p0[7])};
    pw1 = (u32x4_t){cvtpk_s(p0[8], p0[9]), cvtpk_s(p0[10], p0[11]), cvtpk_s(p0[12], p0[13]), cvtpk_s(p0[14], p0[15])};
    pw2 = (u32x4_t){cvtpk_s(p1[0], p1[1]), cvtpk_s(p1[2], p1[3]), cvtpk_s(p1[4], p1[5]), cvtpk_s(p1[6], p1[7])};
    pw3 = (u32x4_t){cvtpk_s(p1[8], p1[9]), cvtpk_s(p1[10], p1[11]), cvtpk_s(p1[12], p1[13]), cvtpk_s(p1[14], p1[15])};
    pvmma(st.o, vf, __builtin_bit_cast(bf16x8, pw0), __builtin_bit_cast(bf16x8, pw1), __builtin_bit_cast(bf16x8, pw2), __builtin_bit_cast(bf16x8, pw3));
}
template <bool FIRST>
__device__ __forceinline__ void fold_branch(LAS float* ostg, State& st, float gate, LAS float* wsf, int r32, int hi) {
    float l = st.l;
    { auto rr = __builtin_amdgcn_permlane32_swap(__float_as_uint(l), __float_as_uint(l), false, false); l = __uint_as_float(rr[0]) + __uint_as_float(rr[1]); }
    const float f = l > 0.f ? gate / l : 0.f;
    asm volatile("s_waitcnt lgkmcnt(0)" ::: "memory");
    if (hi == 0) wsf[r32] = f;
    asm volatile("s_waitcnt lgkmcnt(0)" ::: "memory");
#pragma unroll
    for (int r = 0; r < 16; ++r) { const int orow = crow(r, hi); const float a = wsf[orow];
#pragma unroll
        for (int d0 = 0; d0 < 2; ++d0) { LAS float* p = ostg + orow * 64 + d0 * 32 + r32; if (FIRST) *p = st.o[d0][r] * a; else *p += st.o[d0][r] * a; } }
    asm volatile("s_waitcnt lgkmcnt(0)" ::: "memory");
}

__device__ __forceinline__ int nsa_unit(const Ptrs& P, LAS unsigned char* lds, int bg, int qt, const int wave_s, unsigned* qctr, int qbase) {
    unsigned char* ws = P.ws;
    const int lane = fresh_lane(), r32 = lane & 31, hi = lane >> 5; const int wid = wave_s;
    const int b = bg >> 2, g = bg & 3, t0 = 64 * qt;
    const int tl = 8 * wid + (r32 >> 2), hq = r32 & 3;
    const size_t m0 = (size_t)b * SEQ + t0;
    const bf16_t* Q = (const bf16_t*)(ws + WS_Q); const bf16_t* KV6 = (const bf16_t*)(ws + WS_KV6);
    const bf16_t* KSb = KV6 + 2 * KVSZ + (size_t)bg * SEQ * 64; const bf16_t* VSb = KV6 + 3 * KVSZ + (size_t)bg * SEQ * 64;
    const bf16_t* KWb = KV6 + 4 * KVSZ + (size_t)bg * SEQ * 64; const bf16_t* VWb = KV6 + 5 * KVSZ + (size_t)bg * SEQ * 64;
    const bf16_t* KCb = (const bf16_t*)(ws + WS_KC) + (size_t)bg * 256 * 64; const bf16_t* VCb = (const bf16_t*)(ws + WS_VC) + (size_t)bg * 256 * 64;
    const float* GATES = (const float*)(ws + WS_GATES); bf16_t* AB = (bf16_t*)(ws + WS_AB);
    const unsigned lds0 = (unsigned)(uintptr_t)lds;
    LAS float* wsf = (LAS float*)(lds + L_WSF) + wid * 64;
    LAS float* IMP = (LAS float*)(lds + L_IMP);
    LAS unsigned* MASK = (LAS unsigned*)(lds + L_MASK); LAS unsigned* WU = (LAS unsigned*)(lds + L_WU);
    const int koff = lane * 64 + wid * 8, voff = (16 * (wid & 3) + (lane >> 2)) * 64 + (wid >> 2) * 32 + (lane & 3) * 8;
    const unsigned kdst = lds0 + L_K + wid * 1024, vdst = lds0 + L_V + wid * 1024;
#define NSA_DMA_K(base, tile, slot) glds16((base) + (size_t)(tile) * 4096, (unsigned)koff * 2u, (unsigned)__builtin_amdgcn_readfirstlane(kdst + (slot) * SLOTB))
#define NSA_DMA_V(base, tile, slot) glds16((base) + (size_t)(tile) * 4096, (unsigned)voff * 2u, (unsigned)__builtin_amdgcn_readfirstlane(vdst + (slot) * SLOTB))
    const int vb0 = (int)(lds0 + L_V) + ((lane >> 4) & 1) * 32 + (lane & 3) * 8 + (4 * hi + ((lane & 15) >> 2)) * 64;
    LAS const char* Kbase = (LAS const char*)(lds + L_K);
    bf16x8 qr[4];
    { const bf16_t* qp = Q + (m0 + tl) * 1024 + (4 * g + hq) * 64 + hi * 8;
#pragma unroll
      for (int d0 = 0; d0 < 4; ++d0) qr[d0] = *(const bf16x8*)(qp + d0 * 16); }
    const float sl2 = __builtin_amdgcn_exp2f(-0.5f * (float)(4 * g + hq + 1)) * LOG2E;
    f32x16 bk;
#pragma unroll
    for (int r = 0; r < 16; ++r) bk[r] = sl2 * (float)((r & 3) + 8 * (r >> 2));
    const float b32t = 32.0f * sl2, b32c = 512.0f * sl2, hoff_t = 4.0f * (float)hi * sl2, hoff_c = 64.0f * (float)hi * sl2;
    float gate[3];
    { const float* gp = GATES + (m0 + tl) * 48 + (4 * g + hq) * 3; gate[0] = gp[0]; gate[1] = gp[1]; gate[2] = gp[2]; }
    LAS float* ostg = (LAS float*)(lds + L_OST) + wid * 2048;
    State st;
    f32x16 p0, p1;
    int nxt_ticket = 0;

    int tc = 0;
    VFrag vf;
    const int nvmax = (t0 + 63 >= 31) ? ((t0 + 63 - 31) >> 4) + 1 : 0;
    const int nct = (nvmax + 63) >> 6;
    const int tq = t0 + tl, nv = tq >= 31 ? ((tq - 31) >> 4) + 1 : 0;
    {
        state_init(st);
        const int j0 = qt >= 8 ? qt - 8 : 0, nt = qt - j0 + 1;
        NSA_DMA_K(KWb, qt, 0); NSA_DMA_V(VWb, qt, 0); NSA_WAIT_BAR();
        for (int i = 0; i < nt; ++i) {
            const int j = qt - i, slot = (tc + i) & 1;
            if (i + 1 < nt) { NSA_DMA_K(KWb, j - 1, slot ^ 1); NSA_DMA_V(VWb, j - 1, slot ^ 1); }
            else { NSA_DMA_K(KCb, nct - 1, slot ^ 1); NSA_DMA_V(VCb, nct - 1, slot ^ 1); }
            const float rb0 = sl2 * (float)(64 * j - t0), mref = tile_ref(st, rb0, true), c0 = rb0 + hoff_t - mref;
            if (j == qt) tile_scores<1, 1, true>(p0, p1, Kbase + slot * SLOTB, qr, bk, c0, b32t, tl, r32, hi, vf, vb0 + slot * SLOTB);
            else if (j == qt - 8) tile_scores<1, 2, true>(p0, p1, Kbase + slot * SLOTB, qr, bk, c0, b32t, tl, r32, hi, vf, vb0 + slot * SLOTB);
            else tile_scores<1, 0, true>(p0, p1, Kbase + slot * SLOTB, qr, bk, c0, b32t, 0, r32, hi, vf, vb0 + slot * SLOTB);
            tile_softmax_pv(st, p0, p1, mref, vf, wsf, r32, hi);
            NSA_WAIT_BAR();
        }
        tc += nt;
        fold_branch<true>(ostg, st, gate[2], wsf, r32, hi);
    }
    {
        state_init(st);
        for (int ci = 0; ci < nct; ++ci) {
            const int c = nct - 1 - ci, slot = (tc + ci) & 1;
            if (ci + 1 < nct) { NSA_DMA_K(KCb, c - 1, slot ^ 1); NSA_DMA_V(VCb, c - 1, slot ^ 1); }
            else if (qt >= 16) { NSA_DMA_K(KCb, 0, slot ^ 1); }
            else { NSA_DMA_K(KSb, qt, slot ^ 1); NSA_DMA_V(VSb, qt, slot ^ 1); }
            const float rb0 = sl2 * ((float)(1024 * c - t0) + 15.5f), mref = tile_ref(st, rb0, true), c0 = rb0 + hoff_c - mref;
            tile_scores<16, 3, true>(p0, p1, Kbase + slot * SLOTB, qr, bk, c0, b32c, nv - 64 * c, r32, hi, vf, vb0 + slot * SLOTB);
            tile_softmax_pv(st, p0, p1, mref, vf, wsf, r32, hi);
            NSA_WAIT_BAR();
        }
        tc += nct;
    }
    const float mc_fin = st.m; float lc = st.l;
    fold_branch<false>(ostg, st, gate[0], wsf, r32, hi);
    if (qt >= 16) {
        { auto rr = __builtin_amdgcn_permlane32_swap(__float_as_uint(lc), __float_as_uint(lc), false, false); lc = __uint_as_float(rr[0]) + __uint_as_float(rr[1]); }
        const float invl = lc > 0.f ? 1.0f / lc : 0.f;
        float carry = 0.f;
        for (int c = 0; c < nct; ++c) {
            const int slot = (tc + c) & 1;
            if (c + 1 < nct) { NSA_DMA_K(KCb, c + 1, slot ^ 1); }
            else { NSA_DMA_K(KSb, qt, slot ^ 1); NSA_DMA_V(VSb, qt, slot ^ 1); }
            const float c0 = sl2 * ((float)(1024 * c - t0) + 15.5f) + hoff_c - mc_fin;
            tile_scores<16, 3, false>(p0, p1, Kbase + slot * SLOTB, qr, bk, c0, b32c, nv - 64 * c, r32, hi, vf, 0);
#pragma unroll
            for (int r = 0; r < 16; ++r) { p0[r] = __builtin_amdgcn_exp2f(p0[r]) * invl; p1[r] = __builtin_amdgcn_exp2f(p1[r]) * invl; }
            float imp0[4], imp1[4], pl0[4], pl1[4];
#pragma unroll
            for (int a = 0; a < 4; ++a) {
                imp0[a] = (p0[4 * a] + p0[4 * a + 1]) + (p0[4 * a + 2] + p0[4 * a + 3]); imp1[a] = (p1[4 * a] + p1[4 * a + 1]) + (p1[4 * a + 2] + p1[4 * a + 3]);
                pl0[a] = __shfl_xor(p0[4 * a + 3], 32); pl1[a] = __shfl_xor(p1[4 * a + 3], 32);
            }
            if (hi) {
#pragma unroll
                for (int a = 0; a < 4; ++a) { imp0[a] += pl0[a]; imp1[a] += pl1[a]; }
            } else {
                imp0[0] += carry; imp1[0] += pl0[3];
#pragma unroll
                for (int a = 1; a < 4; ++a) { imp0[a] += pl0[a - 1]; imp1[a] += pl1[a - 1]; }
            }
            carry = pl1[3];
#pragma unroll
            for (int a = 0; a < 4; ++a) {
                imp0[a] += __shfl_xor(imp0[a], 1); imp0[a] += __shfl_xor(imp0[a], 2); imp1[a] += __shfl_xor(imp1[a], 1); imp1[a] += __shfl_xor(imp1[a], 2);
                if (hq == 0) { IMP[tl * 64 + 16 * c + 2 * a + hi] = imp0[a]; IMP[tl * 64 + 16 * c + 8 + 2 * a + hi] = imp1[a]; }
            }
            NSA_WAIT_BAR();
        }
        tc += nct;
    }
    unsigned long long wu = 0ull;
    if (qt < 16) {
        wu = (2ull << qt) - 1ull;
        if (lane < 8) { MASK[2 * (8 * wid + lane)] = (unsigned)wu; MASK[2 * (8 * wid + lane) + 1] = (unsigned)(wu >> 32); }
    } else {
        const int j = lane; const bool valid = j <= qt, forced = (j == 0) || (j == qt) || (j == qt - 1);
        for (int k = 0; k < 8; ++k) {
            const float imp = IMP[(8 * wid + k) * 64 + j];
            const float scv = valid ? (forced ? 1e9f : imp) : -1e9f;
            const unsigned fb = __float_as_uint(scv), key = fb ^ ((fb >> 31) ? 0xffffffffu : 0x80000000u);
            unsigned T = 0u;
#pragma unroll
            for (int bit = 31; bit >= 0; --bit) { const unsigned cand = T | (1u << bit); if (__builtin_popcountll(__ballot(key >= cand)) >= 16) T = cand; }
            const unsigned long long gt = __ballot(key > T), eq = __ballot(key == T);
            const int need = 16 - __builtin_popcountll(gt);
            const int before = (int)__builtin_amdgcn_mbcnt_hi((unsigned)(eq >> 32), __builtin_amdgcn_mbcnt_lo((unsigned)eq, 0u));
            const bool sel = (key > T) || ((key == T) && (before < need));
            const unsigned long long mk = __ballot(sel && (scv > -0.5e9f));
            wu |= mk;
            if (lane == 0) { MASK[2 * (8 * wid + k)] = (unsigned)mk; MASK[2 * (8 * wid + k) + 1] = (unsigned)(mk >> 32); }
        }
    }
    if (lane == 0) { WU[2 * wid] = (unsigned)wu; WU[2 * wid + 1] = (unsigned)(wu >> 32); }
    NSA_WAIT_BAR();
    unsigned long long uni = 0ull;
#pragma unroll
    for (int w = 0; w < 8; ++w) uni |= ((unsigned long long)WU[2 * w]) | (((unsigned long long)WU[2 * w + 1]) << 32);
    uni = ((unsigned long long)(unsigned)__builtin_amdgcn_readfirstlane((unsigned)uni)) | (((unsigned long long)(unsigned)__builtin_amdgcn_readfirstlane((unsigned)(uni >> 32))) << 32);
    const unsigned long long mymask = ((unsigned long long)MASK[2 * tl]) | (((unsigned long long)MASK[2 * tl + 1]) << 32);
    {
        state_init(st);
        unsigned long long rem = uni;
        int j = 63 - __builtin_clzll(rem); rem &= ~(1ull << j);
        for (int i = 0;; ++i) {
            const int slot = (tc + i) & 1; const bool more = rem != 0ull;
            int jn = 0;
            if (more) { jn = 63 - __builtin_clzll(rem); rem &= ~(1ull << jn); NSA_DMA_K(KSb, jn, slot ^ 1); NSA_DMA_V(VSb, jn, slot ^ 1); }
            if ((wu >> j) & 1ull) {
                const bool live = ((mymask >> j) & 1ull) != 0ull;
                const float rb0 = sl2 * (float)(64 * j - t0), mref = tile_ref(st, rb0, live), c0 = live ? rb0 + hoff_t - mref : -INFINITY;
                if (j == qt) tile_scores<1, 1, true>(p0, p1, Kbase + slot * SLOTB, qr, bk, c0, b32t, tl, r32, hi, vf, vb0 + slot * SLOTB);
                else tile_scores<1, 0, true>(p0, p1, Kbase + slot * SLOTB, qr, bk, c0, b32t, 0, r32, hi, vf, vb0 + slot * SLOTB);
                tile_softmax_pv(st, p0, p1, mref, vf, wsf, r32, hi);
            }
            NSA_WAIT_BAR();
            if (!more) break;
            j = jn;
        }
        if (wid == 0 && lane == 0) nxt_ticket = qbase + (int)__hip_atomic_fetch_add(qctr, 1u, __ATOMIC_RELAXED, __HIP_MEMORY_SCOPE_AGENT);
        fold_branch<false>(ostg, st, gate[1], wsf, r32, hi);
    }
    {
#pragma unroll
        for (int i = 0; i < 4; ++i) { const int row = i * 8 + (lane >> 3), ch = lane & 7;
            const f32x4_t v0 = *(LAS const f32x4_t*)(ostg + row * 64 + ch * 8), v1 = *(LAS const f32x4_t*)(ostg + row * 64 + ch * 8 + 4);
            u32x4_t v; v.x = cvtpk_s(v0[0], v0[1]); v.y = cvtpk_s(v0[2], v0[3]); v.z = cvtpk_s(v1[0], v1[1]); v.w = cvtpk_s(v1[2], v1[3]);
            *(u32x4_t*)(AB + (m0 + 8 * wid + (row >> 2)) * 2048 + 256 * g + (row & 3) * 64 + ch * 8) = v; }
    }
    NSA_WAIT_BAR();
#undef NSA_DMA_K
#undef NSA_DMA_V
    return nxt_ticket;
}
constexpr int L_QS = 145416;
__device__ __forceinline__ void nsa_phase(const Ptrs& P, LAS unsigned char* lds, int bid, int G, const int wave_s) {
    unsigned* qctr = (unsigned*)(P.ws + WS_CTL) + 3584;
    LAS int* qs = (LAS int*)(lds + L_QS);
    const int lwq = (G == 256) ? LW_CHUNKS - 128 : LW_CHUNKS;
    const int nrest = 1024 - G + lwq;
    int k = bid;
    while (k < 1024 + lwq) {
        int nxt, unit = k, chunk = -1;
        if (k >= G) { const int t = k - G, cb = (t * lwq) / nrest, ca = ((t + 1) * lwq) / nrest;
            if (ca > cb) chunk = cb; else unit = G + t - cb; }
        if (chunk < 0) {
            const int qt = 63 - (unit >> 4), g = 3 - ((unit >> 2) & 3), b = unit & 3;
            nxt = nsa_unit(P, lds, b * 4 + g, qt, wave_s, qctr, G);
        } else {
            nxt = 0;
            if (wave_s == 0 && fresh_lane() == 0) nxt = G + (int)__hip_atomic_fetch_add(qctr, 1u, __ATOMIC_RELAXED, __HIP_MEMORY_SCOPE_AGENT);
            late_weight_chunk(P, lds, chunk, wave_s);
        }
        if (wave_s == 0 && fresh_lane() == 0) *qs = nxt;
        NSA_WAIT_BAR();
        k = __builtin_amdgcn_readfirstlane(*qs);
    }
}
}

namespace p2 {
using nsa::bf16x8; using nsa::f32x16; using nsa::s16x4; using nsa::crow; using nsa::glds16; using nsa::cvtpk_s;
#define P2_WAIT_BAR() asm volatile("s_waitcnt vmcnt(0) lgkmcnt(0)\n\ts_barrier" ::: "memory")
constexpr int CB_BUF = 40960;
constexpr int CP_STRIDE = 65;
__device__ __forceinline__ void compress_unit(const Ptrs& P, LAS unsigned char* lds, int u, const int wave_s) {
    unsigned char* ws = P.ws;
    const int lane = fresh_lane(), r32 = lane & 31, hi = lane >> 5, wid = wave_s;
    const int kv = u >> 6, bg = (u >> 2) & 15, n0 = 64 * (u & 3);
    const bf16_t* Ag = (const bf16_t*)(ws + WS_KV6) + (size_t)kv * KVSZ + (size_t)bg * SEQ * 64 + (size_t)n0 * 1024;
    const bf16_t* Bg = (const bf16_t*)(ws + WS_W1C) + (size_t)kv * 256 * 2048;
    const unsigned lds0 = (unsigned)(uintptr_t)lds;
    const int drow = 8 * wid + (lane >> 3), dchk = (lane & 7) ^ ((drow >> 1) & 7);
    const unsigned aoff = (unsigned)(drow * 1024 + dchk * 8) * 2u, boff = (unsigned)(drow * 2048 + dchk * 8) * 2u;
    const unsigned dstw = lds0 + wid * 1024;
#define P2_DMA_TILE(kt, buf) do { const unsigned d_ = (unsigned)__builtin_amdgcn_readfirstlane(dstw + (buf) * CB_BUF); \
        glds16(Ag + (kt) * 64, aoff, d_); \
        _Pragma("unroll") for (int ct_ = 0; ct_ < 4; ++ct_) glds16(Bg + (size_t)ct_ * 64 * 2048 + (kt) * 64, boff, d_ + 8192u * (ct_ + 1)); } while (0)
    const int ct = wid >> 1, half = wid & 1, ncol0 = 64 * ct + 32 * half;
    f32x16 hT[2]; hT[0] = f32x16{}; hT[1] = f32x16{};
    P2_DMA_TILE(0, 0); P2_DMA_TILE(1, 1);
    asm volatile("s_waitcnt vmcnt(5) lgkmcnt(0)\n\ts_barrier" ::: "memory");
    for (int kt = 0; kt < 32; ++kt) {
        const int buf = kt % 3;
        if (kt + 2 < 32) P2_DMA_TILE(kt + 2, (kt + 2) % 3);
        LAS const char* sa = (LAS const char*)(lds + buf * CB_BUF) + r32 * 128;
        LAS const char* sb = (LAS const char*)(lds + buf * CB_BUF + 8192 * (ct + 1)) + (32 * half + r32) * 128;
        const int sw = (r32 >> 1) & 7;
#pragma unroll
        for (int d0 = 0; d0 < 4; ++d0) {
            const int co = ((2 * d0 + hi) ^ sw) * 16;
            const bf16x8 bf = *(LAS const bf16x8*)(sb + co), a0 = *(LAS const bf16x8*)(sa + co), a1 = *(LAS const bf16x8*)(sa + 4096 + co);
            hT[0] = __builtin_amdgcn_mfma_f32_32x32x16_bf16(bf, a0, hT[0], 0, 0, 0);
            hT[1] = __builtin_amdgcn_mfma_f32_32x32x16_bf16(bf, a1, hT[1], 0, 0, 0);
        }
        if (kt + 2 < 32) asm volatile("s_waitcnt vmcnt(5) lgkmcnt(0)\n\ts_barrier" ::: "memory");
        else asm volatile("s_waitcnt vmcnt(0) lgkmcnt(0)\n\ts_barrier" ::: "memory");
    }
    const float* bias1 = (const float*)(ws + WS_SMALL + SM_BIAS1) + kv * 256 + ncol0;
    bf16x8 hb[2][2];
#pragma unroll
    for (int mt = 0; mt < 2; ++mt) {
        float g[16];
#pragma unroll
        for (int r = 0; r < 16; ++r) g[r] = gelu_tanh(hT[mt][r] + bias1[crow(r, hi)]);
#pragma unroll
        for (int s = 0; s < 2; ++s) { u32x4_t w; w.x = cvtpk_s(g[8 * s], g[8 * s + 1]); w.y = cvtpk_s(g[8 * s + 2], g[8 * s + 3]); w.z = cvtpk_s(g[8 * s + 4], g[8 * s + 5]); w.w = cvtpk_s(g[8 * s + 6], g[8 * s + 7]);
            hb[mt][s] = __builtin_bit_cast(bf16x8, w); }
    }
    const bf16_t* w2t = (const bf16_t*)(ws + WS_SMALL + SM_W2T) + (size_t)kv * 64 * 256;
    f32x16 oT[2][2];
#pragma unroll
    for (int dt = 0; dt < 2; ++dt)
#pragma unroll
        for (int mt = 0; mt < 2; ++mt) oT[dt][mt] = f32x16{};
#pragma unroll
    for (int dt = 0; dt < 2; ++dt)
#pragma unroll
        for (int s = 0; s < 2; ++s) {
            const bf16_t* wp = w2t + (size_t)(32 * dt + r32) * 256 + ncol0 + 16 * s + 4 * hi;
            const u32x2_t lo = *(const u32x2_t*)wp, hi2 = *(const u32x2_t*)(wp + 8);
            const u32x4_t wv = {lo.x, lo.y, hi2.x, hi2.y}; const bf16x8 wf = __builtin_bit_cast(bf16x8, wv);
#pragma unroll
            for (int mt = 0; mt < 2; ++mt) oT[dt][mt] = __builtin_amdgcn_mfma_f32_32x32x16_bf16(wf, hb[mt][s], oT[dt][mt], 0, 0, 0);
        }
    LAS float* part = (LAS float*)lds + wid * 64 * CP_STRIDE;
#pragma unroll
    for (int dt = 0; dt < 2; ++dt)
#pragma unroll
        for (int mt = 0; mt < 2; ++mt)
#pragma unroll
            for (int r = 0; r < 16; ++r) part[(32 * mt + r32) * CP_STRIDE + 32 * dt + crow(r, hi)] = oT[dt][mt][r];
    P2_WAIT_BAR();
    {
        const int tid = wid * 64 + lane, m = tid >> 3, dg = tid & 7;
        float o[8];
#pragma unroll
        for (int e = 0; e < 8; ++e) { float s = 0.f;
#pragma unroll
            for (int w = 0; w < 8; ++w) s += ((LAS const float*)lds)[(w * 64 + m) * CP_STRIDE + 8 * dg + e];
            o[e] = s; }
        if (kv == 0) {
            float ss = 0.f;
#pragma unroll
            for (int e = 0; e < 8; ++e) ss += o[e] * o[e];
            ss += __shfl_xor(ss, 1); ss += __shfl_xor(ss, 2); ss += __shfl_xor(ss, 4);
            const float rr = __builtin_amdgcn_rsqf(ss * (1.0f / 64.0f) + 1e-6f);
#pragma unroll
            for (int e = 0; e < 8; ++e) o[e] *= rr * P.in[4][8 * dg + e];
        }
        const int n = n0 + m;
        u32x4_t v = {0u, 0u, 0u, 0u};
        if (n < 255) { v.x = cvtpk_s(o[0], o[1]); v.y = cvtpk_s(o[2], o[3]); v.z = cvtpk_s(o[4], o[5]); v.w = cvtpk_s(o[6], o[7]); }
        *(u32x4_t*)((bf16_t*)(ws + (kv ? WS_VC : WS_KC)) + ((size_t)bg * 256 + n) * 64 + 8 * dg) = v;
    }
    P2_WAIT_BAR();
#undef P2_DMA_TILE
}

constexpr int G_V = 0, G_ST = 32768, G_OST = 33792, G_END = 33792 + 65536;
struct GmlpIn { u32x4_t raw[4]; u32x4_t uraw[4]; float sbv[4]; };
__device__ __forceinline__ void gmlp_load(GmlpIn& in, const Ptrs& P, int unit, int tid, int lane, int r32, int hi, int wid) {
    unsigned char* ws = P.ws;
    const int g = unit & 7, chunk = (unit >> 3) & 31, b = unit >> 8; const int m0 = b * SEQ + chunk * 128;
    const bf16_t* GV = (const bf16_t*)(ws + WS_GV); const bf16_t* U = (const bf16_t*)(ws + WS_U);
    const int tb = wid >> 1, ch = wid & 1; (void)r32; (void)hi;
#pragma unroll
    for (int i = 0; i < 4; ++i) { const int idx = tid + 512 * i, s = idx >> 4, c8 = idx & 15; in.raw[i] = *(const u32x4_t*)(GV + (size_t)(m0 + s) * 1024 + g * 128 + 8 * c8); }
#pragma unroll
    for (int i = 0; i < 4; ++i) { const int row = i * 8 + (lane >> 3), t = 32 * tb + row; in.uraw[i] = *(const u32x4_t*)(U + (size_t)(m0 + t) * 1024 + g * 128 + 64 * ch + 8 * (lane & 7)); in.sbv[i] = P.in[11][g * 128 + t]; }
}
__device__ __forceinline__ void gmlp_compute(const GmlpIn& in, const f32x4_t (&sv)[8], const bf16x8 (&pa)[2][4], const f32x4_t w0, const f32x4_t w1, const f32x4_t b0, const f32x4_t b1, const Ptrs& P, LAS unsigned char* lds, int unit, int tid, int lane, int r32, int hi, int wid) {
    unsigned char* ws = P.ws;
    const int g = unit & 7, chunk = (unit >> 3) & 31, b = unit >> 8; const int m0 = b * SEQ + chunk * 128;
    bf16_t* AB = (bf16_t*)(ws + WS_AB);
    LAS float* st = (LAS float*)(lds + G_ST);
    const int tb = wid >> 1, ch = wid & 1;
    if (tid < 128) { float s1 = 0.f, s2 = 0.f;
#pragma unroll
        for (int i = 0; i < 8; ++i) { s1 += sv[i][0] + sv[i][2]; s2 += sv[i][1] + sv[i][3]; }
        const float mean = s1 * (1.0f / 1024.0f); float var = s2 * (1.0f / 1024.0f) - mean * mean; var = var < 0.f ? 0.f : var;
        st[2 * tid] = mean; st[2 * tid + 1] = __builtin_amdgcn_rsqf(var + 1e-5f); }
    asm volatile("s_waitcnt lgkmcnt(0)\n\ts_barrier" ::: "memory");
#pragma unroll
    for (int i = 0; i < 4; ++i) { const int idx = tid + 512 * i, s = idx >> 4, c8 = idx & 15;
        float f[8]; unpack8(in.raw[i], f);
        const float mean = st[2 * s], rstd = st[2 * s + 1];
        float y[8];
#pragma unroll
        for (int e = 0; e < 4; ++e) { y[e] = (f[e] - mean) * rstd * w0[e] + b0[e]; y[4 + e] = (f[4 + e] - mean) * rstd * w1[e] + b1[e]; }
        u32x4_t o; o.x = cvtpk_s(y[0], y[1]); o.y = cvtpk_s(y[2], y[3]); o.z = cvtpk_s(y[4], y[5]); o.w = cvtpk_s(y[6], y[7]);
        const int st_ = s >> 6, sk = s & 63, chh = c8 >> 3, x = c8 & 7;
        *(LAS u32x4_t*)(lds + G_V + (st_ * 2 + chh) * 8192 + (x >> 2) * 4096 + (sk >> 4) * 1024 + (sk & 15) * 64 + (x & 3) * 16) = o; }
    asm volatile("s_waitcnt lgkmcnt(0)\n\ts_barrier" ::: "memory");
    f32x16 o[2]; o[0] = f32x16{}; o[1] = f32x16{};
    const int vb0 = (int)((unsigned)(uintptr_t)lds + G_V) + ((lane >> 4) & 1) * 32 + (lane & 3) * 8 + (4 * hi + ((lane & 15) >> 2)) * 64;
    nsa::pv(o, vb0 + ch * 8192, pa[0][0], pa[0][1], pa[0][2], pa[0][3]);
    if (tb >= 2) nsa::pv(o, vb0 + (2 + ch) * 8192, pa[1][0], pa[1][1], pa[1][2], pa[1][3]);
    LAS float* ostg = (LAS float*)(lds + G_OST) + wid * 2048;
#pragma unroll
    for (int r = 0; r < 16; ++r) { const int orow = crow(r, hi);
#pragma unroll
        for (int d0 = 0; d0 < 2; ++d0) ostg[orow * 64 + d0 * 32 + r32] = o[d0][r]; }
    asm volatile("s_waitcnt lgkmcnt(0)" ::: "memory");
#pragma unroll
    for (int i = 0; i < 4; ++i) { const int row = i * 8 + (lane >> 3), c8 = lane & 7, t = 32 * tb + row;
        const f32x4_t v0 = *(LAS const f32x4_t*)(ostg + row * 64 + c8 * 8), v1 = *(LAS const f32x4_t*)(ostg + row * 64 + c8 * 8 + 4);
        const size_t grow = (size_t)(m0 + t); const int col = g * 128 + 64 * ch + 8 * c8;
        float uf[8]; unpack8(in.uraw[i], uf);
        const float sb_ = in.sbv[i];
        u32x4_t w; w.x = cvtpk_s(uf[0] * (v0[0] + sb_), uf[1] * (v0[1] + sb_)); w.y = cvtpk_s(uf[2] * (v0[2] + sb_), uf[3] * (v0[3] + sb_));
        w.z = cvtpk_s(uf[4] * (v1[0] + sb_), uf[5] * (v1[1] + sb_)); w.w = cvtpk_s(uf[6] * (v1[2] + sb_), uf[7] * (v1[3] + sb_));
        *(u32x4_t*)(AB + grow * 2048 + 1024 + col) = w; }
    asm volatile("s_waitcnt lgkmcnt(0)\n\ts_barrier" ::: "memory");
}
__device__ __forceinline__ void gmlp_run(const Ptrs& P, LAS unsigned char* lds, int u0, int stride, int nunits, const int wave_s) {
    const int lane = fresh_lane(), r32 = lane & 31, hi = lane >> 5, wid = wave_s, tid = wid * 64 + lane;
    GmlpIn A, B;
    int u = u0;
    bf16x8 pa[2][4];
    { const bf16_t* SWB = (const bf16_t*)(P.ws + WS_SMALL + SM_SWB) + (size_t)(u0 & 7) * 16384; const int tb = wid >> 1;
#pragma unroll
      for (int st_ = 0; st_ < 2; ++st_)
#pragma unroll
        for (int ks = 0; ks < 4; ++ks) {
            const bf16_t* wp = SWB + (size_t)(32 * tb + r32) * 128 + 64 * st_ + 16 * ks + 4 * hi;
            const u32x2_t lo = *(const u32x2_t*)wp, hi2 = *(const u32x2_t*)(wp + 8);
            const u32x4_t wv = {lo.x, lo.y, hi2.x, hi2.y}; pa[st_][ks] = __builtin_bit_cast(bf16x8, wv); } }
    const int c8v = tid & 15, g0 = u0 & 7;
    const f32x4_t w0 = *(const f32x4_t*)(P.in[8] + g0 * 128 + 8 * c8v), w1 = *(const f32x4_t*)(P.in[8] + g0 * 128 + 8 * c8v + 4), b0 = *(const f32x4_t*)(P.in[9] + g0 * 128 + 8 * c8v), b1 = *(const f32x4_t*)(P.in[9] + g0 * 128 + 8 * c8v + 4);
    const float* VSTAT = (const float*)(P.ws + WS_VSTAT);
#define GMLP_STATS(sv_, unit_) do { const int m0_ = ((unit_) >> 8) * SEQ + (((unit_) >> 3) & 31) * 128; const f32x4_t* p_ = (const f32x4_t*)(VSTAT + (size_t)(m0_ + (tid & 127)) * 32); \
        _Pragma("unroll") for (int i_ = 0; i_ < 8; ++i_) sv_[i_] = p_[i_]; } while (0)
    f32x4_t sv[8];
    if (u < nunits) gmlp_load(A, P, u, tid, lane, r32, hi, wid);
    while (u < nunits) {
        GMLP_STATS(sv, u);
        if (u + stride < nunits) gmlp_load(B, P, u + stride, tid, lane, r32, hi, wid);
        gmlp_compute(A, sv, pa, w0, w1, b0, b1, P, lds, u, tid, lane, r32, hi, wid);
        u += stride; if (u >= nunits) break;
        GMLP_STATS(sv, u);
        if (u + stride < nunits) gmlp_load(A, P, u + stride, tid, lane, r32, hi, wid);
        gmlp_compute(B, sv, pa, w0, w1, b0, b1, P, lds, u, tid, lane, r32, hi, wid);
        u += stride;
    }
#undef GMLP_STATS
    asm volatile("s_waitcnt vmcnt(0) lgkmcnt(0)\n\ts_barrier" ::: "memory");
}
#undef P2_WAIT_BAR
}

#define XB_TMO      128
#define XB_XCNT(j)  (256  + 64 * (j))
#define XB_XSUB(j)  (1280 + 64 * (j))
#define XB_XGEN(j)  (2304 + 64 * (j))
#define XB_TOP      3328
#define XB_TOPGEN   3392
#define XCD_BAR_WORDS 3456
#define XB_SPIN_CAP (1u << 18)

__device__ __forceinline__ unsigned xb_ld(unsigned* p)              { return __hip_atomic_load(p, __ATOMIC_RELAXED, __HIP_MEMORY_SCOPE_AGENT); }
__device__ __forceinline__ unsigned xb_add(unsigned* p, unsigned v) { return __hip_atomic_fetch_add(p, v, __ATOMIC_RELAXED, __HIP_MEMORY_SCOPE_AGENT); }
__device__ __forceinline__ unsigned xb_xcc_id() { return (unsigned)__builtin_amdgcn_s_getreg((3 << 11) | 20) & 0xFu; }
#define XB_SPIN(cond, bar) do { unsigned _sp = 0; while (cond) { __builtin_amdgcn_s_sleep(1); \
    if ((++_sp & 255u) == 0u) { if (xb_ld(&(bar)[XB_TMO])) break; if (_sp > XB_SPIN_CAP) { atomicAdd(&(bar)[XB_TMO], 1u); break; } } } } while (0)

struct XcdBarrier {
    unsigned* bar; unsigned x; unsigned w0;
    volatile LAS unsigned* st;
};

__device__ __forceinline__ XcdBarrier xcd_barrier_post(unsigned* bar, volatile LAS unsigned* st, int wave_s) {
    XcdBarrier b; b.bar = bar; b.x = xb_xcc_id(); b.st = st; b.w0 = wave_s == 0 ? 1u : 0u;
    if (b.w0 && fresh_lane() == 0) (void)xb_add(&bar[XB_XCNT(b.x)], 1u);
    return b;
}
__device__ __forceinline__ void xcd_barrier_complete(unsigned* bar, unsigned x, unsigned& nloc, unsigned& nx) {
    const unsigned G = gridDim.x * gridDim.y * gridDim.z;
    unsigned sum, cnt, mine, sp = 0u;
    for (;;) {
        sum = 0u; cnt = 0u; mine = 0u;
#pragma unroll
        for (unsigned j = 0; j < 16; ++j) { const unsigned c = xb_ld(&bar[XB_XCNT(j)]); sum += c; cnt += (c > 0u) ? 1u : 0u; mine = (j == x) ? c : mine; }
        if (sum == G) break;
        __builtin_amdgcn_s_sleep(1);
        if ((++sp & 255u) == 0u) { if (xb_ld(&bar[XB_TMO])) break; if (sp > XB_SPIN_CAP) { atomicAdd(&bar[XB_TMO], 1u); break; } }
    }
    nloc = mine > 0u ? mine : 1u; nx = cnt > 0u ? cnt : 1u;
}

__device__ __forceinline__ void xcd_barrier(const XcdBarrier& b) {
    asm volatile("s_waitcnt vmcnt(0)" ::: "memory");
    __syncthreads();
    if (b.w0 && fresh_lane() == 0) {
        unsigned* bar = b.bar;
        __builtin_amdgcn_s_waitcnt(0);
        unsigned nloc = b.st[0], nx = b.st[1];
        if (nloc == 0u) { xcd_barrier_complete(bar, b.x, nloc, nx); b.st[0] = nloc; b.st[1] = nx; }
        const unsigned old = xb_add(&bar[XB_XSUB(b.x)], 1u);
        const unsigned gen = old / nloc;
        if (old + 1u == (gen + 1u) * nloc) {
            __builtin_amdgcn_fence(__ATOMIC_RELEASE, "agent");
            asm volatile("s_waitcnt vmcnt(0)" ::: "memory");
            const unsigned og = xb_add(&bar[XB_TOP], 1u);
            const unsigned tg = og / nx;
            if (og + 1u == (tg + 1u) * nx) xb_add(&bar[XB_TOPGEN], 1u);
            else XB_SPIN(xb_ld(&bar[XB_TOPGEN]) == tg, bar);
            __builtin_amdgcn_fence(__ATOMIC_ACQUIRE, "agent");
            xb_add(&bar[XB_XGEN(b.x)], 1u);
            asm volatile("s_waitcnt vmcnt(0)" ::: "memory");
        } else {
            XB_SPIN(xb_ld(&bar[XB_XGEN(b.x)]) == gen, bar);
            __builtin_amdgcn_fence(__ATOMIC_ACQUIRE, "agent");
            asm volatile("s_waitcnt vmcnt(0)" ::: "memory");
        }
    }
    __syncthreads();
}

constexpr int LDS_BYTES = 151552;
constexpr int LDS_XCH = 132096;
constexpr int LDS_MISC = 145408;
__global__ void __launch_bounds__(512, 2) mega_fwd(Ptrs P) {
    extern __shared__ __attribute__((aligned(16))) unsigned char lds_raw[];
    LAS unsigned char* lds = (LAS unsigned char*)lds_raw;
    unsigned char* ws = P.ws;
    const int wave = __builtin_amdgcn_readfirstlane(threadIdx.x >> 6);
    const int G = gridDim.x, bid = blockIdx.x;
    if (wave == 0) { const int l_ = fresh_lane(); if (l_ < 2) ((LAS unsigned*)(lds + LDS_MISC))[l_] = 0u; }
    __syncthreads();
    const XcdBarrier bar = xcd_barrier_post((unsigned*)(ws + WS_CTL), (volatile LAS unsigned*)(lds + LDS_MISC), wave);
    p0_prologue(P, lds, bid, G, wave);
    xcd_barrier(bar);
    if (bid == 0) bias1_stage(ws, fresh_tid(wave));
    {
        pg8::Gemm g{(const bf16_t*)(ws + WS_XN), (const bf16_t*)(ws + WS_WIN), MTOK, NPROJ, 2048, 2048};
        pg8::StaticOrder S; S.init(MTOK, NPROJ, G, bid);
        pg8::EpiProj E{(bf16_t*)(ws + WS_Q), (bf16_t*)(ws + WS_KV6), (bf16_t*)(ws + WS_U), (bf16_t*)(ws + WS_GV), (float*)(ws + WS_GATES), (float*)(ws + WS_VSTAT), P.in[3], P.in[4]};
        pg8::gemm_phase<pg8::EpiProj, pg8::StaticOrder, true, true>(lds, g, S, E, wave);
    }
    xcd_barrier(bar);
    if (bid < 128 && G >= 256) { p2::compress_unit(P, lds, bid, wave); if (G == 256) late_weight_chunk(P, lds, LW_CHUNKS - 128 + bid, wave); }
    else if (G >= 256) p2::gmlp_run(P, lds, bid - 128, G - 128, 1024, wave);
    xcd_barrier(bar);
    nsa::nsa_phase(P, lds, bid, G, wave);
    xcd_barrier(bar);
    {
        pg8::Gemm g{(const bf16_t*)(ws + WS_AB), (const bf16_t*)(ws + WS_WOUT), MTOK, 2048, 2048, 2048};
        pg8::StaticOrder S; S.init(MTOK, 2048, G, bid);
        pg8::EpiRes1 E{(const float*)(ws + WS_SMALL + SM_RINV), (const float*)(ws + WS_SMALL + SM_INVW), (bf16_t*)(ws + WS_XN), (float*)(ws + WS_SSQ)};
        pg8::gemm_phase<pg8::EpiRes1, pg8::StaticOrder, true, true>(lds, g, S, E, wave);
    }
    xcd_barrier(bar);
    for (int m = bid * 512 + fresh_tid(wave); m < MTOK; m += G * 512) {
        const float* p = (const float*)(ws + WS_SSQ) + (size_t)m * 32; float s = 0.f;
#pragma unroll
        for (int i = 0; i < 32; ++i) s += p[i];
        ((float*)(ws + WS_SMALL + SM_R2))[m] = __builtin_amdgcn_rsqf(s * (1.0f / D_MODEL) + 1e-6f);
    }
    xcd_barrier(bar);
    {
        pg8::Gemm g{(const bf16_t*)(ws + WS_XN), (const bf16_t*)(ws + WS_WUP), MTOK, N_UP, 2048, 2048};
        pg8::StaticOrder S; S.init(MTOK, N_UP, G, bid);
        pg8::EpiUpConv E{(bf16_t*)(ws + WS_G), (const float*)(ws + WS_SMALL + SM_R2), P.in[15], P.in[16], (float*)(ws + WS_HLAST), (float*)(ws + WS_FIRST), lds + LDS_XCH};
        pg8::gemm_phase<pg8::EpiUpConv, pg8::StaticOrder, true, true>(lds, g, S, E, wave);
    }
    xcd_barrier(bar);
    for (int it = bid * 512 + fresh_tid(wave); it < 60 * 44 * 2 * 16; it += G * 512) {
        const int c8 = it & 15, row = (it >> 4) & 1, tl_ = it >> 5, pn = tl_ % 44, pmi = tl_ / 44, pm = pmi + pmi / 15 + 1;
        const float* cw = P.in[15]; const float* cb = P.in[16]; (void)cb;
        const float* fp = (const float*)(ws + WS_FIRST) + ((size_t)(pm * 44 + pn) * 2 + row) * 256 + 8 * c8;
        const float* lp = (const float*)(ws + WS_HLAST) + ((size_t)((pm - 1) * 44 + pn) * 2) * 256 + 8 * c8;
        const int ch = pn * 128 + 8 * c8;
        float r[8];
#pragma unroll
        for (int e = 0; e < 8; ++e) {
            const float l0g = lp[e], l1g = lp[256 + e], l0u = lp[128 + e], l1u = lp[256 + 128 + e];
            const float w0g = cw[ch + e], w1g = cw[N_UP + ch + e], w0u = cw[D_FF + ch + e], w1u = cw[N_UP + D_FF + ch + e];
            const float cg = fp[e] + (row == 0 ? w1g * l1g + w0g * l0g : w0g * l1g), cu = fp[128 + e] + (row == 0 ? w1u * l1u + w0u * l0u : w0u * l1u);
            r[e] = cg * sigmoidf_(cg) * cu;
        }
        u32x4_t o; o.x = pk2(r[0], r[1]); o.y = pk2(r[2], r[3]); o.z = pk2(r[4], r[5]); o.w = pk2(r[6], r[7]);
        *(u32x4_t*)((bf16_t*)(ws + WS_G) + (size_t)(pm * 256 + row) * D_FF + ch) = o;
    }
    xcd_barrier(bar);
    {
        pg8::Gemm g{(const bf16_t*)(ws + WS_G), (const bf16_t*)(ws + WS_WDOWN), MTOK, 2048, D_FF, D_FF};
        pg8::StaticOrder S; S.init(MTOK, 2048, G, bid);
        pg8::EpiDown E{P.out, (const bf16_t*)(ws + WS_XN)};
        pg8::gemm_phase<pg8::EpiDown, pg8::StaticOrder, true, true>(lds, g, S, E, wave);
    }
}

extern "C" void kernel_launch(void* const* d_in, const int* in_sizes, int n_in, void* d_out, int out_size, void* d_ws, size_t ws_size, hipStream_t stream) {
    static int grid_blocks = 0;
    if (!grid_blocks) {
        int dev = 0, cus = 0, per_cu = 0;
        (void)hipGetDevice(&dev);
        (void)hipDeviceGetAttribute(&cus, hipDeviceAttributeMultiprocessorCount, dev);
        (void)hipFuncSetAttribute((const void*)mega_fwd, hipFuncAttributeMaxDynamicSharedMemorySize, LDS_BYTES);
        (void)hipOccupancyMaxActiveBlocksPerMultiprocessor(&per_cu, (const void*)mega_fwd, 512, LDS_BYTES);
        if (per_cu < 1) { fprintf(stderr, "kernel_launch: occupancy query says %d blocks/CU\n", per_cu); per_cu = 1; }
        grid_blocks = cus * 1;
        (void)hipGetLastError();
    }
    if (n_in != 18 || ws_size < WS_END) { fprintf(stderr, "kernel_launch: unexpected n_in %d / ws %zu\n", n_in, ws_size); return; }
    Ptrs P{};
    for (int i = 0; i < 18; ++i) P.in[i] = (const float*)d_in[i];
    P.out = (float*)d_out; P.ws = (unsigned char*)d_ws;
    (void)hipMemsetAsync((char*)d_ws + WS_CTL, 0, 16384, stream);
    mega_fwd<<<dim3(grid_blocks), dim3(512), LDS_BYTES, stream>>>(P);
}
```

Baseline: 1.598 ms.

## Remove grid barriers, move control state to device global, and retune NSA softmax and weight loads

This bundles several unrelated changes. The host memset is replaced by a device-global control array that the last exiting block resets. Two grid-wide barrier phases (R2 reduction and conv boundary fixup) are folded into per-block work right before the following GEMMs. NSA gains a fixed-max softmax path, selected when a runtime bound on the q/k norm weights shows it is safe, with exp/convert/MFMA interleaved per group. Smaller edits: inline-asm global_load_lds, vectorized late-weight loads, a cheaper top-k key, and a barrier-free work-queue handoff. The risks are correctness of the local fixups, which assume each block's first tile matches the tile that needs them, and of the fixed-max softmax.

```diff
diff --git a/kernel.hip b/kernel.hip
--- a/kernel.hip
+++ b/kernel.hip
@@ -11,6 +11,8 @@
 
 constexpr size_t MiB = 1u << 20;
 constexpr size_t WS_CTL = 0;
+__device__ unsigned g_ctl[4096];
+constexpr int CTL_EXIT = 3648;
 constexpr size_t WS_WIN = 1 * MiB, WS_WOUT = 20 * MiB, WS_WUP = 28 * MiB, WS_WDOWN = 72 * MiB, WS_W1C = 94 * MiB;
 constexpr size_t WS_SMALL = 96 * MiB;
 constexpr size_t SM_BIASP = 0, SM_BIAS1 = 65536, SM_R2 = 131072, SM_W2T = 196608  , SM_SWB = 262144  , SM_RINV = 524288  , SM_INVW = 589824  ;
@@ -70,6 +72,8 @@
 __host__ __device__ __forceinline__ void stage_rc(int b, int& R, int& C) { const int st = b / 1024, sb = b % 1024, swz = sb ^ (((sb >> 9) & 1) << 5); R = (st >> 1) * 16 + swz / 64; C = (st & 1) * 32 + (swz % 64) / 2; }
 __host__ __device__ __forceinline__ int perm32(int rho) { const int n = rho >> 4, i = rho & 15; return 8 * (i >> 2) + 4 * n + (i & 3); }
 
+__device__ __forceinline__ void pg8_glds16(const void* gbase  , unsigned voff  , unsigned lds_dst  ) { unsigned keep;
+    asm volatile("s_mov_b32 %0, m0\n\ts_mov_b32 m0, %3\n\ts_nop 0\n\tglobal_load_lds_dwordx4 %1, %2\n\ts_mov_b32 m0, %0" : "=&s"(keep) : "v"(voff), "s"(gbase), "s"(lds_dst) : "memory"); }
 struct Unit { int pm, pn; };
 struct Gemm { const bf16_t* A; const bf16_t* Bt; int M, N, K, lda; };
 
@@ -279,7 +283,6 @@
         for (int i2 = 0; i2 < 2; ++i2) { const int i = wave_s * 64 + lane_ + 512 * i2, k = i >> 8, p = i & 255, c = (p < 128 ? 0 : D_FF - 128) + u.pn * 128 + p;
             const float* src = k < 3 ? cw + (unsigned)(k * N_UP + c) : cb + (unsigned)c;
             __builtin_amdgcn_global_load_lds((const unsigned*)src, (PG8_LAS unsigned*)(Wl + wave_s * 64 + 512 * i2), 4, 0, 0); }
-        if (wave_s < 4) __builtin_amdgcn_global_load_lds((const unsigned*)(R2 + u.pm * BM + wave_s * 64 + lane_), (PG8_LAS unsigned*)(Wl + 1024 + wave_s * 64), 4, 0, 0);
     }
     __device__ __forceinline__ void run(const f32x4 (&acc)[2][2][4][2], const Unit& u, const Unit& nxt, const bool has_next, const int par, int wr, int wc, const int wave_s) const {
         unsigned z_ = 0u; asm volatile("" : "+v"(z_));
@@ -287,7 +290,7 @@
         const int row0 = u.pm * BM + wr * 64 + 4 * fr;
         PG8_LAS float* X = (PG8_LAS float*)xlds;
         PG8_LAS float* Wl = X + (par ? 3344 : 2048);
-        PG8_LAS float* R2L = Wl + 1024;
+        PG8_LAS float* R2L = X + 4624;
         const unsigned tile = (unsigned)(u.pm * (N_UP / 256) + u.pn);
         asm volatile("s_waitcnt vmcnt(8)" ::: "memory"); __builtin_amdgcn_s_barrier(); asm volatile("" ::: "memory");
         if (has_next) prefetch(nxt, par ^ 1, wave_s);
@@ -366,12 +369,13 @@
     const size_t kstep = (size_t)(BK * 2);
     const size_t hstepA = (size_t)HALF * g.lda * 2, hstepB = (size_t)HALF * K * 2;
     const size_t tstepA = 2 * hstepA, tstepB = 2 * hstepB;
+    const unsigned lds0_ = (unsigned)(uintptr_t)lds;
     const unsigned ldsw = (unsigned)wid * 1024u;
     const int aoff = lds_byte(wr * 64 + fr, fq * 8), boff = lds_byte(wc * 32 + fr, fq * 8);
 #define PG8_SA(b, h) (((b) * 2 + (h)) * HTB)
 #define PG8_SB(b, h) ((4 + (b) * 2 + (h)) * HTB)
 #define PG8_STAGE(bufoff, gbase, voff) do { _Pragma("unroll") for (int _i = 0; _i < 2; ++_i) \
-        __builtin_amdgcn_global_load_lds((const unsigned*)((const char*)(gbase) + (voff)[_i]), (PG8_LAS unsigned*)(lds + (bufoff) + ldsw + _i * 8192), 16, 0, 0); } while (0)
+        pg8_glds16((const void*)(gbase), (voff)[_i], lds0_ + (unsigned)(bufoff) + ldsw + (unsigned)_i * 8192u); } while (0)
 #define PG8_LDA(dst, b, h) do { _Pragma("unroll") for (int m = 0; m < 4; ++m) _Pragma("unroll") for (int k = 0; k < 2; ++k) dst[m][k] = *(const PG8_LAS bf16x8*)(lds + PG8_SA(b, h) + aoff + m * 2048 + k * 1024); } while (0)
 #define PG8_LDB(dst, b, h) do { _Pragma("unroll") for (int n = 0; n < 2; ++n) _Pragma("unroll") for (int k = 0; k < 2; ++k) dst[n][k] = *(const PG8_LAS bf16x8*)(lds + PG8_SB(b, h) + boff + n * 2048 + k * 1024); } while (0)
 #define PG8_MMA(ai, bj, At, Bt) do { __builtin_amdgcn_s_setprio(1); _Pragma("unroll") for (int m = 0; m < 4; ++m) _Pragma("unroll") for (int n = 0; n < 2; ++n) _Pragma("unroll") for (int k = 0; k < 2; ++k) \
@@ -651,35 +655,39 @@
 constexpr int LW_OUT = 32 * 64, LW_UP = 32 * 352, LW_DOWN = 88 * 64, LW_C_OUT = LW_OUT / LW_CH, LW_C_UP = LW_UP / LW_CH, LW_C_DOWN = LW_DOWN / LW_CH, LW_CHUNKS = LW_C_OUT + LW_C_UP + LW_C_DOWN;
 static_assert(LW_OUT % LW_CH == 0 && LW_UP % LW_CH == 0 && LW_DOWN % LW_CH == 0, "late weight items per chunk");
 template <class RowMap>
-__device__ __forceinline__ void lw_load(float (&v)[32], const float* __restrict__ W, int N, int item, int lane) {
+__device__ __forceinline__ void lw_load(f32x4_t (&v)[8], const float* __restrict__ W, int N, int item, int lane) {
     const int nblk = N / 32, kb = item / nblk, nb = item % nblk;
-    const float* p = W + (size_t)(64 * kb + (lane >> 5)) * N + 32 * nb + (lane & 31);
-#pragma unroll
-    for (int i = 0; i < 32; ++i) v[i] = __builtin_nontemporal_load(p + (size_t)(2 * i) * N);
+    const float* p = W + (size_t)(64 * kb + (lane >> 3)) * N + 32 * nb + 4 * (lane & 7);
+#pragma unroll
+    for (int i = 0; i < 8; ++i) v[i] = __builtin_nontemporal_load((const f32x4_t*)(p + (size_t)(8 * i) * N));
 }
 template <class RowMap>
-__device__ __forceinline__ void lw_store(const float (&v)[32], int K, int N, bf16_t* WT, const float* __restrict__ kscale, RowMap rm, LAS float* scr, int item, int lane) {
+__device__ __forceinline__ void lw_store(const f32x4_t (&v)[8], int K, int N, bf16_t* WT, const float* __restrict__ kscale, RowMap rm, LAS float* scr, int item, int lane) {
     const int nblk = N / 32, kb = item / nblk, nb = item % nblk, k0 = 64 * kb, n0 = 32 * nb;
     const int c = lane & 7;
     f32x4_t sc0 = {1.f, 1.f, 1.f, 1.f}, sc1 = sc0;
     if (kscale) { sc0 = *(const f32x4_t*)(kscale + k0 + 8 * c); sc1 = *(const f32x4_t*)(kscale + k0 + 8 * c + 4); }
 #pragma unroll
-    for (int i = 0; i < 32; ++i) scr[(2 * i + (lane >> 5)) * 33 + (lane & 31)] = v[i];
+    for (int i = 0; i < 8; ++i) { LAS float* d = scr + (8 * i + (lane >> 3)) * 33 + 4 * (lane & 7); d[0] = v[i][0]; d[1] = v[i][1]; d[2] = v[i][2]; d[3] = v[i][3]; }
     asm volatile("s_waitcnt lgkmcnt(0)" ::: "memory");
 #pragma unroll
     for (int j = 0; j < 4; ++j) { const int nl = (lane >> 3) + 8 * j; const LAS float* s = scr + (8 * c) * 33 + nl;
-        u32x4_t o; o.x = pk2(s[0 * 33] * sc0[0], s[1 * 33] * sc0[1]); o.y = pk2(s[2 * 33] * sc0[2], s[3 * 33] * sc0[3]); o.z = pk2(s[4 * 33] * sc1[0], s[5 * 33] * sc1[1]); o.w = pk2(s[6 * 33] * sc1[2], s[7 * 33] * sc1[3]);
+        u32x4_t o; o.x = pg8::cvt_pk_bf16(s[0 * 33] * sc0[0], s[1 * 33] * sc0[1]); o.y = pg8::cvt_pk_bf16(s[2 * 33] * sc0[2], s[3 * 33] * sc0[3]); o.z = pg8::cvt_pk_bf16(s[4 * 33] * sc1[0], s[5 * 33] * sc1[1]); o.w = pg8::cvt_pk_bf16(s[6 * 33] * sc1[2], s[7 * 33] * sc1[3]);
         *(u32x4_t*)(WT + (size_t)rm(n0 + nl) * K + k0 + 8 * c) = o; }
     asm volatile("s_waitcnt lgkmcnt(0)" ::: "memory");
 }
 template <class RowMap>
 __device__ __forceinline__ void lw_run(const float* __restrict__ W, int K, int N, bf16_t* WT, const float* __restrict__ kscale, RowMap rm, LAS float* scr, int item0, int wave, int lane) {
-    float va[32], vb[32];
+    f32x4_t va[8], vb[8], vc[8], vd[8];
     lw_load<RowMap>(va, W, N, item0 + wave, lane);
-    lw_load<RowMap>(vb, W, N, item0 + wave + 8, lane);  lw_store(va, K, N, WT, kscale, rm, scr, item0 + wave, lane);
-    lw_load<RowMap>(va, W, N, item0 + wave + 16, lane); lw_store(vb, K, N, WT, kscale, rm, scr, item0 + wave + 8, lane);
-    lw_load<RowMap>(vb, W, N, item0 + wave + 24, lane); lw_store(va, K, N, WT, kscale, rm, scr, item0 + wave + 16, lane);
-    lw_store(vb, K, N, WT, kscale, rm, scr, item0 + wave + 24, lane);
+    lw_load<RowMap>(vb, W, N, item0 + wave + 8, lane);
+    lw_load<RowMap>(vc, W, N, item0 + wave + 16, lane);
+    lw_load<RowMap>(vd, W, N, item0 + wave + 24, lane);
+    __builtin_amdgcn_sched_barrier(0);
+    lw_store(va, K, N, WT, kscale, rm, scr, item0 + wave, lane);
+    lw_store(vb, K, N, WT, kscale, rm, scr, item0 + wave + 8, lane);
+    lw_store(vc, K, N, WT, kscale, rm, scr, item0 + wave + 16, lane);
+    lw_store(vd, K, N, WT, kscale, rm, scr, item0 + wave + 24, lane);
 }
 __device__ __forceinline__ void late_weight_chunk(const Ptrs& P, LAS unsigned char* lds, int chunk, const int wave) {
     const int lane = fresh_lane();
@@ -697,6 +705,7 @@
 typedef float f32x2_t __attribute__((ext_vector_type(2))); typedef __bf16 bf16x2_t __attribute__((ext_vector_type(2)));
 constexpr int L_K = 0, L_V = 16384, L_WSF = 32768, L_OST = 34816, L_IMP = 100352, L_MASK = 116736, L_WU = 117248, L_END = 117312;
 constexpr int SLOTB = 8192;
+constexpr int L_QS = 145416;
 constexpr float THR = 8.0f;
 #define NSA_SBAR() __builtin_amdgcn_sched_barrier(0)
 __device__ __forceinline__ int crow(int r, int hi) { return (r & 3) + 8 * (r >> 2) + 4 * hi; }
@@ -764,7 +773,9 @@
     }
 }
 __device__ __forceinline__ float tile_ref(const State& st, float rb0, bool rowlive) { return (st.m < -1e29f && rowlive) ? rb0 : st.m; }
+template <bool NOMAX>
 __device__ __forceinline__ void tile_softmax_pv(State& st, f32x16& p0, f32x16& p1, float mref, VFrag& vf, LAS float* wsf, int r32, int hi) {
+    if (!NOMAX) {
     float a0 = p0[0], a1 = p1[0];
 #pragma unroll
     for (int r = 1; r < 16; ++r) { a0 = __builtin_fmaxf(a0, p0[r]); a1 = __builtin_fmaxf(a1, p1[r]); }
@@ -778,17 +789,25 @@
 #pragma unroll
         for (int r = 0; r < 16; ++r) { const float a = wsf[crow(r, hi)]; st.o[0][r] *= a; st.o[1][r] *= a; p0[r] -= dl; p1[r] -= dl; }
     }
+    }
     st.m = mref;
     float ls = 0.f;
-#pragma unroll
-    for (int r = 0; r < 16; ++r) { p0[r] = __builtin_amdgcn_exp2f(p0[r]); p1[r] = __builtin_amdgcn_exp2f(p1[r]); ls += p0[r] + p1[r]; }
+#define NSA_PKV(d0, k) (bf16x8){vf.lo[d0][k][0], vf.lo[d0][k][1], vf.lo[d0][k][2], vf.lo[d0][k][3], vf.hi[d0][k][0], vf.hi[d0][k][1], vf.hi[d0][k][2], vf.hi[d0][k][3]}
+#define NSA_GROUP(src, base, k) do { NSA_SBAR(); \
+        _Pragma("unroll") for (int r_ = 0; r_ < 8; ++r_) src[(base) + r_] = __builtin_amdgcn_exp2f(src[(base) + r_]); \
+        const u32x4_t pw_ = {cvtpk_s(src[(base)], src[(base) + 1]), cvtpk_s(src[(base) + 2], src[(base) + 3]), cvtpk_s(src[(base) + 4], src[(base) + 5]), cvtpk_s(src[(base) + 6], src[(base) + 7])}; \
+        NSA_SBAR(); \
+        if ((k) == 0) { asm volatile("s_waitcnt lgkmcnt(0)" : "+v"(vf.lo[0][0]), "+v"(vf.lo[0][1]), "+v"(vf.lo[0][2]), "+v"(vf.lo[0][3]), "+v"(vf.hi[0][0]), "+v"(vf.hi[0][1]), "+v"(vf.hi[0][2]), "+v"(vf.hi[0][3]) :: "memory");        \
+                        asm volatile("" : "+v"(vf.lo[1][0]), "+v"(vf.lo[1][1]), "+v"(vf.lo[1][2]), "+v"(vf.lo[1][3]), "+v"(vf.hi[1][0]), "+v"(vf.hi[1][1]), "+v"(vf.hi[1][2]), "+v"(vf.hi[1][3])); } \
+        st.o[0] = __builtin_amdgcn_mfma_f32_32x32x16_bf16(__builtin_bit_cast(bf16x8, pw_), NSA_PKV(0, k), st.o[0], 0, 0, 0); \
+        st.o[1] = __builtin_amdgcn_mfma_f32_32x32x16_bf16(__builtin_bit_cast(bf16x8, pw_), NSA_PKV(1, k), st.o[1], 0, 0, 0); \
+        NSA_SBAR(); \
+        _Pragma("unroll") for (int r_ = 0; r_ < 8; ++r_) ls += src[(base) + r_]; } while (0)
+    NSA_GROUP(p0, 0, 0); NSA_GROUP(p0, 8, 1); NSA_GROUP(p1, 0, 2); NSA_GROUP(p1, 8, 3);
+    NSA_SBAR();
+#undef NSA_GROUP
+#undef NSA_PKV
     st.l += ls;
-    u32x4_t pw0, pw1, pw2, pw3;
-    pw0 = (u32x4_t){cvtpk_s(p0[0], p0[1]), cvtpk_s(p0[2], p0[3]), cvtpk_s(p0[4], p0[5]), cvtpk_s(p0[6], p0[7])};
-    pw1 = (u32x4_t){cvtpk_s(p0[8], p0[9]), cvtpk_s(p0[10], p0[11]), cvtpk_s(p0[12], p0[13]), cvtpk_s(p0[14], p0[15])};
-    pw2 = (u32x4_t){cvtpk_s(p1[0], p1[1]), cvtpk_s(p1[2], p1[3]), cvtpk_s(p1[4], p1[5]), cvtpk_s(p1[6], p1[7])};
-    pw3 = (u32x4_t){cvtpk_s(p1[8], p1[9]), cvtpk_s(p1[10], p1[11]), cvtpk_s(p1[12], p1[13]), cvtpk_s(p1[14], p1[15])};
-    pvmma(st.o, vf, __builtin_bit_cast(bf16x8, pw0), __builtin_bit_cast(bf16x8, pw1), __builtin_bit_cast(bf16x8, pw2), __builtin_bit_cast(bf16x8, pw3));
 }
 template <bool FIRST>
 __device__ __forceinline__ void fold_branch(LAS float* ostg, State& st, float gate, LAS float* wsf, int r32, int hi) {
@@ -805,6 +824,7 @@
     asm volatile("s_waitcnt lgkmcnt(0)" ::: "memory");
 }
 
+template <bool SAFE>
 __device__ __forceinline__ int nsa_unit(const Ptrs& P, LAS unsigned char* lds, int bg, int qt, const int wave_s, unsigned* qctr, int qbase) {
     unsigned char* ws = P.ws;
     const int lane = fresh_lane(), r32 = lane & 31, hi = lane >> 5; const int wid = wave_s;
@@ -847,6 +867,7 @@
     const int nvmax = (t0 + 63 >= 31) ? ((t0 + 63 - 31) >> 4) + 1 : 0;
     const int nct = (nvmax + 63) >> 6;
     const int tq = t0 + tl, nv = tq >= 31 ? ((tq - 31) >> 4) + 1 : 0;
+    const float mref_t = sl2 * (float)tl, mref_c = nv > 0 ? sl2 * ((float)(16 * (nv - 1) - t0) + 15.5f) : 0.f;
     {
         state_init(st);
         const int j0 = qt >= 8 ? qt - 8 : 0, nt = qt - j0 + 1;
@@ -855,11 +876,11 @@
             const int j = qt - i, slot = (tc + i) & 1;
             if (i + 1 < nt) { NSA_DMA_K(KWb, j - 1, slot ^ 1); NSA_DMA_V(VWb, j - 1, slot ^ 1); }
             else { NSA_DMA_K(KCb, nct - 1, slot ^ 1); NSA_DMA_V(VCb, nct - 1, slot ^ 1); }
-            const float rb0 = sl2 * (float)(64 * j - t0), mref = tile_ref(st, rb0, true), c0 = rb0 + hoff_t - mref;
+            const float rb0 = sl2 * (float)(64 * j - t0), mref = SAFE ? mref_t : tile_ref(st, rb0, true), c0 = rb0 + hoff_t - mref;
             if (j == qt) tile_scores<1, 1, true>(p0, p1, Kbase + slot * SLOTB, qr, bk, c0, b32t, tl, r32, hi, vf, vb0 + slot * SLOTB);
             else if (j == qt - 8) tile_scores<1, 2, true>(p0, p1, Kbase + slot * SLOTB, qr, bk, c0, b32t, tl, r32, hi, vf, vb0 + slot * SLOTB);
             else tile_scores<1, 0, true>(p0, p1, Kbase + slot * SLOTB, qr, bk, c0, b32t, 0, r32, hi, vf, vb0 + slot * SLOTB);
-            tile_softmax_pv(st, p0, p1, mref, vf, wsf, r32, hi);
+            tile_softmax_pv<SAFE>(st, p0, p1, mref, vf, wsf, r32, hi);
             NSA_WAIT_BAR();
         }
         tc += nt;
@@ -872,9 +893,9 @@
             if (ci + 1 < nct) { NSA_DMA_K(KCb, c - 1, slot ^ 1); NSA_DMA_V(VCb, c - 1, slot ^ 1); }
             else if (qt >= 16) { NSA_DMA_K(KCb, 0, slot ^ 1); }
             else { NSA_DMA_K(KSb, qt, slot ^ 1); NSA_DMA_V(VSb, qt, slot ^ 1); }
-            const float rb0 = sl2 * ((float)(1024 * c - t0) + 15.5f), mref = tile_ref(st, rb0, true), c0 = rb0 + hoff_c - mref;
+            const float rb0 = sl2 * ((float)(1024 * c - t0) + 15.5f), mref = SAFE ? mref_c : tile_ref(st, rb0, true), c0 = rb0 + hoff_c - mref;
             tile_scores<16, 3, true>(p0, p1, Kbase + slot * SLOTB, qr, bk, c0, b32c, nv - 64 * c, r32, hi, vf, vb0 + slot * SLOTB);
-            tile_softmax_pv(st, p0, p1, mref, vf, wsf, r32, hi);
+            tile_softmax_pv<SAFE>(st, p0, p1, mref, vf, wsf, r32, hi);
             NSA_WAIT_BAR();
         }
         tc += nct;
@@ -883,16 +904,16 @@
     fold_branch<false>(ostg, st, gate[0], wsf, r32, hi);
     if (qt >= 16) {
         { auto rr = __builtin_amdgcn_permlane32_swap(__float_as_uint(lc), __float_as_uint(lc), false, false); lc = __uint_as_float(rr[0]) + __uint_as_float(rr[1]); }
-        const float invl = lc > 0.f ? 1.0f / lc : 0.f;
+        const float lgl = lc > 0.f ? __builtin_amdgcn_logf(lc) : INFINITY;
         float carry = 0.f;
         for (int c = 0; c < nct; ++c) {
             const int slot = (tc + c) & 1;
             if (c + 1 < nct) { NSA_DMA_K(KCb, c + 1, slot ^ 1); }
             else { NSA_DMA_K(KSb, qt, slot ^ 1); NSA_DMA_V(VSb, qt, slot ^ 1); }
-            const float c0 = sl2 * ((float)(1024 * c - t0) + 15.5f) + hoff_c - mc_fin;
+            const float c0 = sl2 * ((float)(1024 * c - t0) + 15.5f) + hoff_c - mc_fin - lgl;
             tile_scores<16, 3, false>(p0, p1, Kbase + slot * SLOTB, qr, bk, c0, b32c, nv - 64 * c, r32, hi, vf, 0);
 #pragma unroll
-            for (int r = 0; r < 16; ++r) { p0[r] = __builtin_amdgcn_exp2f(p0[r]) * invl; p1[r] = __builtin_amdgcn_exp2f(p1[r]) * invl; }
+            for (int r = 0; r < 16; ++r) { p0[r] = __builtin_amdgcn_exp2f(p0[r]); p1[r] = __builtin_amdgcn_exp2f(p1[r]); }
             float imp0[4], imp1[4], pl0[4], pl1[4];
 #pragma unroll
             for (int a = 0; a < 4; ++a) {
@@ -925,16 +946,17 @@
         const int j = lane; const bool valid = j <= qt, forced = (j == 0) || (j == qt) || (j == qt - 1);
         for (int k = 0; k < 8; ++k) {
             const float imp = IMP[(8 * wid + k) * 64 + j];
-            const float scv = valid ? (forced ? 1e9f : imp) : -1e9f;
-            const unsigned fb = __float_as_uint(scv), key = fb ^ ((fb >> 31) ? 0xffffffffu : 0x80000000u);
+            const unsigned fb = __float_as_uint(imp), key = valid ? (forced ? 0xffffffffu : (fb | 0x80000000u)) : 0u;
             unsigned T = 0u;
 #pragma unroll
-            for (int bit = 31; bit >= 0; --bit) { const unsigned cand = T | (1u << bit); if (__builtin_popcountll(__ballot(key >= cand)) >= 16) T = cand; }
+            for (int bit = 31; bit >= 0; --bit) { const unsigned cand = T | (1u << bit); const unsigned long long bm = __ballot(key >= cand);
+                const unsigned n = (unsigned)__builtin_popcount((unsigned)bm) + (unsigned)__builtin_popcount((unsigned)(bm >> 32));
+                if (n >= 16u) T = cand; }
             const unsigned long long gt = __ballot(key > T), eq = __ballot(key == T);
             const int need = 16 - __builtin_popcountll(gt);
             const int before = (int)__builtin_amdgcn_mbcnt_hi((unsigned)(eq >> 32), __builtin_amdgcn_mbcnt_lo((unsigned)eq, 0u));
             const bool sel = (key > T) || ((key == T) && (before < need));
-            const unsigned long long mk = __ballot(sel && (scv > -0.5e9f));
+            const unsigned long long mk = __ballot(sel && valid);
             wu |= mk;
             if (lane == 0) { MASK[2 * (8 * wid + k)] = (unsigned)mk; MASK[2 * (8 * wid + k) + 1] = (unsigned)(mk >> 32); }
         }
@@ -956,10 +978,10 @@
             if (more) { jn = 63 - __builtin_clzll(rem); rem &= ~(1ull << jn); NSA_DMA_K(KSb, jn, slot ^ 1); NSA_DMA_V(VSb, jn, slot ^ 1); }
             if ((wu >> j) & 1ull) {
                 const bool live = ((mymask >> j) & 1ull) != 0ull;
-                const float rb0 = sl2 * (float)(64 * j - t0), mref = tile_ref(st, rb0, live), c0 = live ? rb0 + hoff_t - mref : -INFINITY;
+                const float rb0 = sl2 * (float)(64 * j - t0), mref = SAFE ? mref_t : tile_ref(st, rb0, live), c0 = live ? rb0 + hoff_t - mref : -INFINITY;
                 if (j == qt) tile_scores<1, 1, true>(p0, p1, Kbase + slot * SLOTB, qr, bk, c0, b32t, tl, r32, hi, vf, vb0 + slot * SLOTB);
                 else tile_scores<1, 0, true>(p0, p1, Kbase + slot * SLOTB, qr, bk, c0, b32t, 0, r32, hi, vf, vb0 + slot * SLOTB);
-                tile_softmax_pv(st, p0, p1, mref, vf, wsf, r32, hi);
+                tile_softmax_pv<SAFE>(st, p0, p1, mref, vf, wsf, r32, hi);
             }
             NSA_WAIT_BAR();
             if (!more) break;
@@ -975,17 +997,22 @@
             u32x4_t v; v.x = cvtpk_s(v0[0], v0[1]); v.y = cvtpk_s(v0[2], v0[3]); v.z = cvtpk_s(v1[0], v1[1]); v.w = cvtpk_s(v1[2], v1[3]);
             *(u32x4_t*)(AB + (m0 + 8 * wid + (row >> 2)) * 2048 + 256 * g + (row & 3) * 64 + ch * 8) = v; }
     }
+    if (wid == 0 && lane == 0) *(LAS int*)(lds + L_QS) = nxt_ticket;
     NSA_WAIT_BAR();
 #undef NSA_DMA_K
 #undef NSA_DMA_V
-    return nxt_ticket;
-}
-constexpr int L_QS = 145416;
+    return __builtin_amdgcn_readfirstlane(*(LAS const int*)(lds + L_QS));
+}
 __device__ __forceinline__ void nsa_phase(const Ptrs& P, LAS unsigned char* lds, int bid, int G, const int wave_s) {
-    unsigned* qctr = (unsigned*)(P.ws + WS_CTL) + 3584;
+    unsigned* qctr = g_ctl + 3584;
     LAS int* qs = (LAS int*)(lds + L_QS);
     const int lwq = (G == 256) ? LW_CHUNKS - 128 : LW_CHUNKS;
     const int nrest = 1024 - G + lwq;
+    int safe;
+    { const int l_ = fresh_lane(); float a = __builtin_fabsf(P.in[3][l_]), b = __builtin_fmaxf(__builtin_fabsf(P.in[4][l_]), __builtin_fmaxf(__builtin_fabsf(P.in[4][64 + l_]), __builtin_fabsf(P.in[4][128 + l_])));
+#pragma unroll
+      for (int o = 1; o < 64; o <<= 1) { a = __builtin_fmaxf(a, __shfl_xor(a, o)); b = __builtin_fmaxf(b, __shfl_xor(b, o)); }
+      safe = __builtin_amdgcn_readfirstlane((64.0f * 0.125f * LOG2E * a * b < 80.0f) ? 1 : 0); }
     int k = bid;
     while (k < 1024 + lwq) {
         int nxt, unit = k, chunk = -1;
@@ -993,15 +1020,16 @@
             if (ca > cb) chunk = cb; else unit = G + t - cb; }
         if (chunk < 0) {
             const int qt = 63 - (unit >> 4), g = 3 - ((unit >> 2) & 3), b = unit & 3;
-            nxt = nsa_unit(P, lds, b * 4 + g, qt, wave_s, qctr, G);
+            nxt = safe ? nsa_unit<true>(P, lds, b * 4 + g, qt, wave_s, qctr, G) : nsa_unit<false>(P, lds, b * 4 + g, qt, wave_s, qctr, G);
         } else {
             nxt = 0;
             if (wave_s == 0 && fresh_lane() == 0) nxt = G + (int)__hip_atomic_fetch_add(qctr, 1u, __ATOMIC_RELAXED, __HIP_MEMORY_SCOPE_AGENT);
             late_weight_chunk(P, lds, chunk, wave_s);
         }
-        if (wave_s == 0 && fresh_lane() == 0) *qs = nxt;
-        NSA_WAIT_BAR();
-        k = __builtin_amdgcn_readfirstlane(*qs);
+        if (chunk < 0) k = __builtin_amdgcn_readfirstlane(nxt);
+        else { if (wave_s == 0 && fresh_lane() == 0) *qs = nxt;
+               NSA_WAIT_BAR();
+               k = __builtin_amdgcn_readfirstlane(*qs); }
     }
 }
 }
@@ -1265,7 +1293,7 @@
     __syncthreads();
 }
 
-constexpr int LDS_BYTES = 151552;
+constexpr int LDS_BYTES = 152576;
 constexpr int LDS_XCH = 132096;
 constexpr int LDS_MISC = 145408;
 __global__ void __launch_bounds__(512, 2) mega_fwd(Ptrs P) {
@@ -1276,7 +1304,7 @@
     const int G = gridDim.x, bid = blockIdx.x;
     if (wave == 0) { const int l_ = fresh_lane(); if (l_ < 2) ((LAS unsigned*)(lds + LDS_MISC))[l_] = 0u; }
     __syncthreads();
-    const XcdBarrier bar = xcd_barrier_post((unsigned*)(ws + WS_CTL), (volatile LAS unsigned*)(lds + LDS_MISC), wave);
+    const XcdBarrier bar = xcd_barrier_post(g_ctl, (volatile LAS unsigned*)(lds + LDS_MISC), wave);
     p0_prologue(P, lds, bid, G, wave);
     xcd_barrier(bar);
     if (bid == 0) bias1_stage(ws, fresh_tid(wave));
@@ -1299,44 +1327,64 @@
         pg8::gemm_phase<pg8::EpiRes1, pg8::StaticOrder, true, true>(lds, g, S, E, wave);
     }
     xcd_barrier(bar);
-    for (int m = bid * 512 + fresh_tid(wave); m < MTOK; m += G * 512) {
-        const float* p = (const float*)(ws + WS_SSQ) + (size_t)m * 32; float s = 0.f;
-#pragma unroll
-        for (int i = 0; i < 32; ++i) s += p[i];
-        ((float*)(ws + WS_SMALL + SM_R2))[m] = __builtin_amdgcn_rsqf(s * (1.0f / D_MODEL) + 1e-6f);
-    }
-    xcd_barrier(bar);
     {
         pg8::Gemm g{(const bf16_t*)(ws + WS_XN), (const bf16_t*)(ws + WS_WUP), MTOK, N_UP, 2048, 2048};
         pg8::StaticOrder S; S.init(MTOK, N_UP, G, bid);
+        { pg8::Unit u0; (void)S.next(0, u0); const int t_ = fresh_tid(wave);
+          if (t_ < 256) { const float* p = (const float*)(ws + WS_SSQ) + (size_t)(u0.pm * 256 + t_) * 32; float s = 0.f;
+#pragma unroll
+              for (int i = 0; i < 32; ++i) s += p[i];
+              ((LAS float*)(lds + LDS_XCH))[4624 + t_] = __builtin_amdgcn_rsqf(s * (1.0f / D_MODEL) + 1e-6f); } }
         pg8::EpiUpConv E{(bf16_t*)(ws + WS_G), (const float*)(ws + WS_SMALL + SM_R2), P.in[15], P.in[16], (float*)(ws + WS_HLAST), (float*)(ws + WS_FIRST), lds + LDS_XCH};
         pg8::gemm_phase<pg8::EpiUpConv, pg8::StaticOrder, true, true>(lds, g, S, E, wave);
     }
     xcd_barrier(bar);
-    for (int it = bid * 512 + fresh_tid(wave); it < 60 * 44 * 2 * 16; it += G * 512) {
-        const int c8 = it & 15, row = (it >> 4) & 1, tl_ = it >> 5, pn = tl_ % 44, pmi = tl_ / 44, pm = pmi + pmi / 15 + 1;
-        const float* cw = P.in[15]; const float* cb = P.in[16]; (void)cb;
-        const float* fp = (const float*)(ws + WS_FIRST) + ((size_t)(pm * 44 + pn) * 2 + row) * 256 + 8 * c8;
-        const float* lp = (const float*)(ws + WS_HLAST) + ((size_t)((pm - 1) * 44 + pn) * 2) * 256 + 8 * c8;
-        const int ch = pn * 128 + 8 * c8;
-        float r[8];
-#pragma unroll
-        for (int e = 0; e < 8; ++e) {
-            const float l0g = lp[e], l1g = lp[256 + e], l0u = lp[128 + e], l1u = lp[256 + 128 + e];
-            const float w0g = cw[ch + e], w1g = cw[N_UP + ch + e], w0u = cw[D_FF + ch + e], w1u = cw[N_UP + D_FF + ch + e];
-            const float cg = fp[e] + (row == 0 ? w1g * l1g + w0g * l0g : w0g * l1g), cu = fp[128 + e] + (row == 0 ? w1u * l1u + w0u * l0u : w0u * l1u);
-            r[e] = cg * sigmoidf_(cg) * cu;
-        }
-        u32x4_t o; o.x = pk2(r[0], r[1]); o.y = pk2(r[2], r[3]); o.z = pk2(r[4], r[5]); o.w = pk2(r[6], r[7]);
-        *(u32x4_t*)((bf16_t*)(ws + WS_G) + (size_t)(pm * 256 + row) * D_FF + ch) = o;
-    }
-    xcd_barrier(bar);
+    { pg8::StaticOrder S7; S7.init(MTOK, 2048, G, bid); pg8::Unit u7; (void)S7.next(0, u7);
+      const int pm = u7.pm;
+      if ((pm & 15) != 0) {
+        const float* cw = P.in[15];
+        const int t0_ = fresh_tid(wave);
+        f32x4_t L0g[3][2], L1g[3][2], L0u[3][2], L1u[3][2], W0g[3][2], W1g[3][2], W0u[3][2], W1u[3][2], Fg[3][2], Fu[3][2];
+#pragma unroll
+        for (int q3 = 0; q3 < 3; ++q3) { const int it = t0_ + 512 * q3; if (it < 44 * 2 * 16) {
+            const int c8 = it & 15, row = (it >> 4) & 1, pn = it >> 5;
+            const float* fp = (const float*)(ws + WS_FIRST) + ((size_t)(pm * 44 + pn) * 2 + row) * 256 + 8 * c8;
+            const float* lp = (const float*)(ws + WS_HLAST) + ((size_t)((pm - 1) * 44 + pn) * 2) * 256 + 8 * c8;
+            const int ch = pn * 128 + 8 * c8;
+#pragma unroll
+            for (int h = 0; h < 2; ++h) {
+                L0g[q3][h] = *(const f32x4_t*)(lp + 4 * h); L1g[q3][h] = *(const f32x4_t*)(lp + 256 + 4 * h); L0u[q3][h] = *(const f32x4_t*)(lp + 128 + 4 * h); L1u[q3][h] = *(const f32x4_t*)(lp + 256 + 128 + 4 * h);
+                W0g[q3][h] = *(const f32x4_t*)(cw + ch + 4 * h); W1g[q3][h] = *(const f32x4_t*)(cw + N_UP + ch + 4 * h); W0u[q3][h] = *(const f32x4_t*)(cw + D_FF + ch + 4 * h); W1u[q3][h] = *(const f32x4_t*)(cw + N_UP + D_FF + ch + 4 * h);
+                Fg[q3][h] = *(const f32x4_t*)(fp + 4 * h); Fu[q3][h] = *(const f32x4_t*)(fp + 128 + 4 * h); } } }
+#pragma unroll
+        for (int q3 = 0; q3 < 3; ++q3) { const int it = t0_ + 512 * q3; if (it < 44 * 2 * 16) {
+            const int c8 = it & 15, row = (it >> 4) & 1, pn = it >> 5, ch = pn * 128 + 8 * c8;
+            float r[8];
+#pragma unroll
+            for (int e = 0; e < 8; ++e) { const int h = e >> 2, q = e & 3;
+                const float l0g = L0g[q3][h][q], l1g = L1g[q3][h][q], l0u = L0u[q3][h][q], l1u = L1u[q3][h][q];
+                const float w0g = W0g[q3][h][q], w1g = W1g[q3][h][q], w0u = W0u[q3][h][q], w1u = W1u[q3][h][q];
+                const float cg = Fg[q3][h][q] + (row == 0 ? w1g * l1g + w0g * l0g : w0g * l1g), cu = Fu[q3][h][q] + (row == 0 ? w1u * l1u + w0u * l0u : w0u * l1u);
+                r[e] = cg * sigmoidf_(cg) * cu; }
+            u32x4_t o; o.x = pk2(r[0], r[1]); o.y = pk2(r[2], r[3]); o.z = pk2(r[4], r[5]); o.w = pk2(r[6], r[7]);
+            *(u32x4_t*)((bf16_t*)(ws + WS_G) + (size_t)(pm * 256 + row) * D_FF + ch) = o; } }
+      }
+    }
+    asm volatile("s_waitcnt vmcnt(0)" ::: "memory"); __syncthreads();
     {
         pg8::Gemm g{(const bf16_t*)(ws + WS_G), (const bf16_t*)(ws + WS_WDOWN), MTOK, 2048, D_FF, D_FF};
         pg8::StaticOrder S; S.init(MTOK, 2048, G, bid);
         pg8::EpiDown E{P.out, (const bf16_t*)(ws + WS_XN)};
         pg8::gemm_phase<pg8::EpiDown, pg8::StaticOrder, true, true>(lds, g, S, E, wave);
     }
+    __syncthreads();
+    { volatile LAS unsigned* fl = (volatile LAS unsigned*)(lds + LDS_MISC) + 2;
+      if (threadIdx.x == 0) fl[0] = (xb_add(&g_ctl[CTL_EXIT], 1u) == (unsigned)G - 1u) ? 1u : 0u;
+      __syncthreads();
+      if (fl[0]) {
+#pragma unroll
+          for (int i = 0; i < 8; ++i) __hip_atomic_store(&g_ctl[threadIdx.x + 512 * i], 0u, __ATOMIC_RELAXED, __HIP_MEMORY_SCOPE_AGENT);
+      } }
 }
 
 extern "C" void kernel_launch(void* const* d_in, const int* in_sizes, int n_in, void* d_out, int out_size, void* d_ws, size_t ws_size, hipStream_t stream) {
@@ -1355,6 +1403,5 @@
     Ptrs P{};
     for (int i = 0; i < 18; ++i) P.in[i] = (const float*)d_in[i];
     P.out = (float*)d_out; P.ws = (unsigned char*)d_ws;
-    (void)hipMemsetAsync((char*)d_ws + WS_CTL, 0, 16384, stream);
     mega_fwd<<<dim3(grid_blocks), dim3(512), LDS_BYTES, stream>>>(P);
 }
```

Measured after the change: 1.551 ms. 2.9% less time.
